# Kernel tuning notes

Hardware: AMD Instinct MI355X
Metric: run time of the kernel (lower is better)

Reference implementation:

```python
"""Hybrid bidirectional encoder trunk: DEPTH layers of parallel head groups.

Each layer: h = RMSNorm(x); one combined input projection h @ w_in is split into
three branches (bidirectional S5 state-space group, 2-D neighbourhood attention,
LongNet-style dilated sliding-window attention), each with its own SiLU gate path.
The gated branch outputs are concatenated over head groups and passed through a
single output projection, then added to the residual. A final RMSNorm follows.

Inputs:  x (BATCH, SEQ, D_MODEL) float32 plus per-layer parameters (leading DEPTH axis)
         and one T5 relative-position bias table shared by all layers.
Output:  (BATCH, SEQ, D_MODEL)
"""
import jax, jax.numpy as jnp
from jax import lax
import numpy as np

D_MODEL = 1024
BATCH = 4
SEQ = 4096
DEPTH = 2

HEAD_DIM = 64
W_SSM = 512
W_NA = 512
W_DIL = 512
MIX_WIDTH = W_SSM + W_NA + W_DIL
SSM_GROUP = 16
SSM_GROUPS = W_SSM // SSM_GROUP
SSM_STATE = 64
N_DIRS = 2
NA_HEADS = W_NA // HEAD_DIM
DIL_HEADS = W_DIL // HEAD_DIM
GRID_W = 64
NA_MAX_ROWS = 8
NA_COLS = 16
DIL_PATTERNS = ((128, 1), (512, 4), (2048, 16))
DIL_PAD = 1024
Q_BLOCK = 128
T5_BUCKETS = 32
T5_MAX_DIST = 1024
DT_MIN = 1e-3
DT_MAX = 1e-1
RMS_EPS = 1e-6
NEG_INF = -1e30
IN_COLS = 2 * W_SSM + 4 * W_NA + 4 * W_DIL
SPLIT_SIZES = (W_SSM, W_SSM, W_NA, W_NA, W_NA, W_NA, W_DIL, W_DIL, W_DIL, W_DIL)


def rmsnorm(x, g):
    xf = x.astype(jnp.float32)
    y = xf * lax.rsqrt(jnp.mean(xf * xf, axis=-1, keepdims=True) + RMS_EPS)
    return (y * g.astype(jnp.float32)).astype(x.dtype)


def _t5_bucket(rel):
    """T5 bidirectional relative-position bucket for static integer offsets (key - query)."""
    nb = T5_BUCKETS // 2
    max_exact = nb // 2
    n = np.abs(rel)
    large = max_exact + (np.log(np.maximum(n, 1) / max_exact) / np.log(T5_MAX_DIST / max_exact)
                         * (nb - max_exact)).astype(np.int32)
    large = np.minimum(large, nb - 1)
    return (np.where(rel > 0, nb, 0) + np.where(n < max_exact, n, large)).astype(np.int32)


def _ssm_combine(left, right):
    a_l, b_l = left
    a_r, b_r = right
    return a_r * a_l, a_r * b_l + b_r


def ssm_branch(xa, lam_re, lam_im, log_dt, b_re, b_im, c_re, c_im, d_skip, glu_w, glu_b):
    """Bidirectional S5: groups of 16 channels drive a 64-dim complex diagonal state (MIMO)."""
    f32 = jnp.float32
    bsz, s, _ = xa.shape
    u = xa.astype(f32).reshape(bsz, s, SSM_GROUPS, SSM_GROUP)
    y = d_skip.astype(f32).reshape(SSM_GROUPS, SSM_GROUP) * u
    for direction in range(N_DIRS):
        lam = lax.complex(lam_re[direction].astype(f32), lam_im[direction].astype(f32))
        dt = jnp.exp(log_dt[direction].astype(f32))[:, None]
        lam_bar = jnp.exp(lam * dt)
        b = lax.complex(b_re[direction].astype(f32), b_im[direction].astype(f32))
        b_bar = ((lam_bar - 1.0) / lam)[..., None] * b
        bu = jnp.einsum('gpc,bsgc->bsgp', b_bar, u)
        decay = jnp.broadcast_to(lam_bar, bu.shape)
        _, h = lax.associative_scan(_ssm_combine, (decay, bu), axis=1, reverse=(direction == 1))
        c = lax.complex(c_re[direction].astype(f32), c_im[direction].astype(f32))
        y = y + jnp.einsum('gcp,bsgp->bsgc', c, h).real
    y = y.reshape(bsz, s, W_SSM)
    g = jax.nn.gelu(y)
    out = g * jax.nn.sigmoid(g @ glu_w.astype(f32) + glu_b.astype(f32))
    return out.astype(xa.dtype)


def na_branch(q, k, v, rpb):
    """2-D neighbourhood attention over the (ROWS, GRID_W) token grid, window wr x NA_COLS."""
    bsz, s, _ = q.shape
    rows = s // GRID_W
    wr = min(NA_MAX_ROWS, rows)

    def heads(t):
        return t.reshape(bsz, rows, GRID_W, NA_HEADS, HEAD_DIM).transpose(0, 3, 1, 2, 4)

    q5 = heads(q) * (HEAD_DIM ** -0.5)
    k5 = heads(k)
    v5 = heads(v)
    j = np.arange(GRID_W)
    col_start = np.clip(j - NA_COLS // 2, 0, GRID_W - NA_COLS)
    col_idx = col_start[:, None] + np.arange(NA_COLS)[None, :]
    col_rel = col_idx - j[:, None] + (NA_COLS - 1)
    rpb_cols = rpb[:, :, col_rel]

    def row_fn(r):
        rs = jnp.clip(r - wr // 2, 0, rows - wr)
        qr = lax.dynamic_index_in_dim(q5, r, axis=2, keepdims=False)
        kr = lax.dynamic_slice_in_dim(k5, rs, wr, axis=2)[:, :, :, col_idx]
        vr = lax.dynamic_slice_in_dim(v5, rs, wr, axis=2)[:, :, :, col_idx]
        row_rel = rs + jnp.arange(wr) - r + (NA_MAX_ROWS - 1)
        bias = jnp.take(rpb_cols, row_rel, axis=1).transpose(0, 2, 1, 3)
        logits = jnp.einsum('bhjd,bhrjcd->bhjrc', qr, kr).astype(jnp.float32) + bias.astype(jnp.float32)
        p = jax.nn.softmax(logits.reshape(bsz, NA_HEADS, GRID_W, wr * NA_COLS), axis=-1)
        p = p.reshape(logits.shape).astype(v.dtype)
        return jnp.einsum('bhjrc,bhrjcd->bhjd', p, vr)

    out = lax.map(row_fn, jnp.arange(rows))
    return out.transpose(1, 0, 3, 2, 4).reshape(bsz, s, W_NA)


def dilated_branch(q, k, v, t5_bias):
    """Centred dilated sliding-window attention, patterns merged by softmax denominators."""
    bsz, s, _ = q.shape

    def heads(t):
        return t.reshape(bsz, s, DIL_HEADS, HEAD_DIM).transpose(0, 2, 1, 3)

    pad = ((0, 0), (0, 0), (DIL_PAD, DIL_PAD), (0, 0))
    qh = heads(q) * (HEAD_DIM ** -0.5)
    kp = jnp.pad(heads(k), pad)
    vp = jnp.pad(heads(v), pad)
    qi = np.arange(Q_BLOCK)
    patterns = []
    for w, d in DIL_PATTERNS:
        half = (w // 2) // d
        steps = np.arange(-half, half + 1)
        rel = d * steps
        bias = t5_bias[_t5_bucket(rel)].T
        idx = qi[:, None] + d * (steps + half)[None, :]
        patterns.append((d, half, rel, idx, bias))

    def block_fn(s0):
        qb = lax.dynamic_slice_in_dim(qh, s0, Q_BLOCK, axis=2)
        lses, outs = [], []
        for d, half, rel, idx, bias in patterns:
            seg_len = Q_BLOCK + 2 * half * d
            start = s0 + DIL_PAD - half * d
            kg = lax.dynamic_slice_in_dim(kp, start, seg_len, axis=2)[:, :, idx]
            vg = lax.dynamic_slice_in_dim(vp, start, seg_len, axis=2)[:, :, idx]
            logits = jnp.einsum('bhqd,bhqkd->bhqk', qb, kg).astype(jnp.float32) + bias[:, None, :].astype(jnp.float32)
            pos = s0 + qi[:, None] + rel[None, :]
            logits = jnp.where((pos >= 0) & (pos < s), logits, NEG_INF)
            m = jnp.max(logits, axis=-1, keepdims=True)
            p = jnp.exp(logits - m)
            den = jnp.sum(p, axis=-1, keepdims=True)
            outs.append(jnp.einsum('bhqk,bhqkd->bhqd', p, vg.astype(jnp.float32)) / den)
            lses.append(m + jnp.log(den))
        wts = jax.nn.softmax(jnp.stack(lses), axis=0)
        return jnp.sum(wts * jnp.stack(outs), axis=0).astype(q.dtype)

    out = lax.map(block_fn, jnp.arange(s // Q_BLOCK) * Q_BLOCK)
    return out.transpose(1, 0, 3, 2, 4).reshape(bsz, s, W_DIL)


def setup_inputs(seed: int = 0) -> dict:
    key = jax.random.key(seed)
    ks = jax.random.split(key, 20)
    f32 = jnp.float32
    G, P, C = SSM_GROUPS, SSM_STATE, SSM_GROUP
    nrm = lambda k, shape, sc: jax.random.normal(k, shape, f32) * sc
    lam_im_base = jnp.pi * jnp.arange(P, dtype=f32)
    return {
        "x": nrm(ks[0], (BATCH, SEQ, D_MODEL), 1.0),
        "norm_g": 1.0 + nrm(ks[1], (DEPTH, D_MODEL), 0.02),
        "w_in": nrm(ks[2], (DEPTH, D_MODEL, IN_COLS), D_MODEL ** -0.5),
        "w_out": nrm(ks[3], (DEPTH, MIX_WIDTH, D_MODEL), MIX_WIDTH ** -0.5),
        "ssm_lam_re": -0.5 + nrm(ks[4], (DEPTH, N_DIRS, G, P), 0.01),
        "ssm_lam_im": lam_im_base + nrm(ks[5], (DEPTH, N_DIRS, G, P), 0.01),
        "ssm_log_dt": jax.random.uniform(ks[6], (DEPTH, N_DIRS, G), f32, np.log(DT_MIN), np.log(DT_MAX)),
        "ssm_b_re": nrm(ks[7], (DEPTH, N_DIRS, G, P, C), (2 * C) ** -0.5),
        "ssm_b_im": nrm(ks[8], (DEPTH, N_DIRS, G, P, C), (2 * C) ** -0.5),
        "ssm_c_re": nrm(ks[9], (DEPTH, N_DIRS, G, C, P), P ** -0.5),
        "ssm_c_im": nrm(ks[10], (DEPTH, N_DIRS, G, C, P), P ** -0.5),
        "ssm_d": nrm(ks[11], (DEPTH, W_SSM), 1.0),
        "glu_w": nrm(ks[12], (DEPTH, W_SSM, W_SSM), W_SSM ** -0.5),
        "glu_b": nrm(ks[13], (DEPTH, W_SSM), 0.01),
        "na_rpb": nrm(ks[14], (DEPTH, NA_HEADS, 2 * NA_MAX_ROWS - 1, 2 * NA_COLS - 1), 0.1),
        "t5_bias": nrm(ks[15], (T5_BUCKETS, DIL_HEADS), 0.1),
        "final_g": 1.0 + nrm(ks[16], (D_MODEL,), 0.02),
    }


def reference(x, norm_g, w_in, w_out, ssm_lam_re, ssm_lam_im, ssm_log_dt, ssm_b_re, ssm_b_im,
              ssm_c_re, ssm_c_im, ssm_d, glu_w, glu_b, na_rpb, t5_bias, final_g):
    split_points = [int(v) for v in np.cumsum(SPLIT_SIZES)[:-1]]
    for l in range(DEPTH):
        h = rmsnorm(x, norm_g[l])
        proj = h @ w_in[l]
        xa, za, qb, kb, vb, zb, qc, kc, vc, zc = jnp.split(proj, split_points, axis=-1)
        ya = ssm_branch(xa, ssm_lam_re[l], ssm_lam_im[l], ssm_log_dt[l], ssm_b_re[l], ssm_b_im[l],
                        ssm_c_re[l], ssm_c_im[l], ssm_d[l], glu_w[l], glu_b[l]) * jax.nn.silu(za)
        yb = na_branch(qb, kb, vb, na_rpb[l]) * jax.nn.silu(zb)
        yc = dilated_branch(qc, kc, vc, t5_bias) * jax.nn.silu(zc)
        x = x + jnp.concatenate([ya, yb, yc], axis=-1) @ w_out[l]
    return rmsnorm(x, final_g)
```

## Files before the change

kernel.hip:

```cpp
#include <hip/hip_runtime.h>
#include <cstdio>
#include <cstdint>
#include <cmath>

typedef unsigned short bf16_t;

constexpr int NB = 4, SEQ = 4096, DM = 1024, NTOK = NB * SEQ, DEPTH = 2;
constexpr int IN_COLS = 5120, MIXW = 1536;
constexpr float RMS_EPS = 1e-6f;
constexpr int LCH = 16;
constexpr int NCHUNK = SEQ / LCH;
constexpr int NCHUNK_TOT = NB * NCHUNK;
constexpr int PLD = 4608;
constexpr int PC_ZA = 0, PC_QB = 512, PC_QC = 1024, PC_KB = 1536, PC_VB = 2048, PC_ZB = 2560, PC_KC = 3072, PC_VC = 3584, PC_ZC = 4096;
__host__ __device__ __forceinline__ int inproj_src_col(int n) {
    if (n < 512) return n;
    const int pc = n - 512, s = pc >> 9;
    const int seg = (s == 0) ? 1 : (s == 1) ? 2 : (s == 2) ? 6 : (s == 3) ? 3 : (s == 4) ? 4 : (s == 5) ? 5 : (s == 6) ? 7 : (s == 7) ? 8 : 9;
    return seg * 512 + (pc & 511);
}

constexpr size_t OFF_CTL = 0;
constexpr size_t OFF_SS = 1u << 20;
constexpr size_t OFF_PROJ = 2u << 20;
constexpr size_t SZ_PROJ = (size_t)NTOK * PLD * 2;
constexpr size_t OFF_XAG = OFF_PROJ + SZ_PROJ;
constexpr size_t SZ_XAG = (size_t)32 * NCHUNK_TOT * 512 * 2;
constexpr size_t OFF_XB = OFF_XAG + SZ_XAG;
constexpr size_t SZ_XB = (size_t)NTOK * DM * 2;
constexpr size_t OFF_G = OFF_XB + SZ_XB;
constexpr size_t SZ_G = (size_t)NTOK * 512 * 2;
constexpr size_t OFF_W = OFF_G + SZ_G;
constexpr size_t WS_NEED_NAIVE = OFF_W;

__host__ __device__ __forceinline__ unsigned f2bf(float f) { unsigned u = __builtin_bit_cast(unsigned, f); return (u + 0x7fffu + ((u >> 16) & 1u)) >> 16; }
__host__ __device__ __forceinline__ float bf2f(bf16_t b) { return __builtin_bit_cast(float, (unsigned)b << 16); }

__device__ __forceinline__ int hw_lane() { int r; asm volatile("v_mbcnt_lo_u32_b32 %0, -1, 0\n\tv_mbcnt_hi_u32_b32 %0, -1, %0" : "=v"(r)); return r; }
namespace pg8 {
#define PG8_LAS __attribute__((address_space(3)))
typedef short bf16x8 __attribute__((ext_vector_type(8)));
typedef float f32x4 __attribute__((ext_vector_type(4)));
typedef unsigned u32x4 __attribute__((ext_vector_type(4)));
typedef unsigned u32x2 __attribute__((ext_vector_type(2)));
constexpr int BM = 256, BK = 64, HALF = 128, HTB = HALF * BK * 2  , STAGE_BYTES = 8 * HTB, NXCD = 8, WGM = 8;

__host__ __device__ __forceinline__ int lds_byte(int r, int c) { const int st = (r >> 4) * 2 + (c >> 5), rr = r & 15, cc = c & 31, ob = rr * 64 + cc * 2; return st * 1024 + (ob ^ (((ob >> 9) & 1) << 5)); }
__host__ __device__ __forceinline__ void stage_rc(int b, int& R, int& C) { const int st = b / 1024, sb = b % 1024, swz = sb ^ (((sb >> 9) & 1) << 5); R = (st >> 1) * 16 + swz / 64; C = (st & 1) * 32 + (swz % 64) / 2; }
__host__ __device__ __forceinline__ int perm32(int rho) { const int n = rho >> 4, i = rho & 15; return 8 * (i >> 2) + 4 * n + (i & 3); }

struct Unit { int pm, pn, bz; };
struct Gemm { const bf16_t* A; const bf16_t* Bt; int lda, ldb, K; size_t a_bz, b_bz; };

struct StaticOrder {
    int nM, nN, nwg, G, c;
    __host__ __device__ void init(int M, int N, int G_, int c_) { nM = M / BM; nN = N / BM; nwg = nM * nN; G = G_; c = c_; }
    __host__ __device__ bool next(int i, Unit& u) const {
        const long L = (long)i * G + c; if (L >= nwg) return false;
        int wgid = (int)L; { const int q = nwg / NXCD, r = nwg % NXCD, xcd = wgid % NXCD, off = wgid / NXCD; wgid = (xcd < r ? xcd * (q + 1) : r * (q + 1) + (xcd - r) * q) + off; }
        const int nig = WGM * nN, gid = wgid / nig, fm = gid * WGM, gsz = (nM - fm) < WGM ? (nM - fm) : WGM;
        u.pm = fm + ((wgid % nig) % gsz); u.pn = (wgid % nig) / gsz; u.bz = 0; return true;
    }
};
struct BatchOrder {
    int nM, nwg, G, c;
    __host__ __device__ void init(int nM_, int nBatch, int G_, int c_) { nM = nM_; nwg = nM_ * nBatch; G = G_; c = c_; }
    __host__ __device__ bool next(int i, Unit& u) const {
        const long L = (long)i * G + c; if (L >= nwg) return false;
        u.bz = (int)L >> 2; u.pm = (int)L & 3; u.pn = 0; return true;
    }
};

__device__ __forceinline__ unsigned cvt_pk_bf16(float lo, float hi) { unsigned r; asm volatile("v_cvt_pk_bf16_f32 %0, %1, %2" : "=v"(r) : "v"(lo), "v"(hi)); return r; }
__device__ __forceinline__ u32x4 pack8(const f32x4 v0, const f32x4 v1) { u32x4 w; w.x = cvt_pk_bf16(v0[0], v0[1]); w.y = cvt_pk_bf16(v0[2], v0[3]); w.z = cvt_pk_bf16(v1[0], v1[1]); w.w = cvt_pk_bf16(v1[2], v1[3]); return w; }
__device__ __forceinline__ float bfl(unsigned w) { return __builtin_bit_cast(float, w << 16); }
__device__ __forceinline__ float bfh(unsigned w) { return __builtin_bit_cast(float, w & 0xffff0000u); }


struct EpiInProj {
    static constexpr bool PERM = true, AFTER_DRAIN = false;
    const float* sspart; bf16_t* proj; bf16_t* xag;
    __device__ __forceinline__ void operator()(const f32x4 (&acc)[2][2][4][2], const Unit& u, int wr, int wc, int fr, int fq) const {
        const int row0 = u.pm * BM + wr * 64 + fr, colt = u.pn * BM + wc * 32 + 8 * fq;
#pragma unroll
        for (int ai = 0; ai < 2; ++ai)
#pragma unroll
            for (int m = 0; m < 4; ++m) {
                const int row = row0 + ai * HALF + m * 16;
                const f32x4* sp = (const f32x4*)(sspart + (size_t)row * 16);
                const f32x4 s0 = sp[0], s1 = sp[1], s2 = sp[2], s3 = sp[3];
                const float ss = (((s0[0] + s0[1]) + (s0[2] + s0[3])) + ((s1[0] + s1[1]) + (s1[2] + s1[3]))) + (((s2[0] + s2[1]) + (s2[2] + s2[3])) + ((s3[0] + s3[1]) + (s3[2] + s3[3])));
                const float rinv = rsqrtf(ss * (1.0f / DM) + RMS_EPS);
#pragma unroll
                for (int bj = 0; bj < 2; ++bj) {
                    const int col = colt + bj * HALF;
                    const u32x4 w = pack8(acc[ai][bj][m][0] * rinv, acc[ai][bj][m][1] * rinv);
                    bf16_t* dst = (u.pn < 2) ? xag + ((size_t)(col >> 4) * NCHUNK_TOT + (row >> 4)) * 512 + (row & 15) * 16 + (col & 15)
                                             : proj + (size_t)row * PLD + (col - 512);
                    *(u32x4*)dst = w;
                }
                asm volatile("" ::: "memory");
            }
    }
};
struct EpiE {
    static constexpr bool PERM = true, AFTER_DRAIN = false;
    float* E;
    __device__ __forceinline__ void operator()(const f32x4 (&acc)[2][2][4][2], const Unit& u, int wr, int wc, int fr, int fq) const {
        const int row0 = u.pm * BM + wr * 64 + fr, colt = wc * 32 + 8 * fq;
#pragma unroll
        for (int ai = 0; ai < 2; ++ai)
#pragma unroll
            for (int m = 0; m < 4; ++m) {
                float* rp = E + ((size_t)u.bz * NCHUNK_TOT + row0 + ai * HALF + m * 16) * 256 + colt;
#pragma unroll
                for (int bj = 0; bj < 2; ++bj) { *(f32x4*)(rp + bj * HALF) = acc[ai][bj][m][0]; *(f32x4*)(rp + bj * HALF + 4) = acc[ai][bj][m][1]; }
                asm volatile("" ::: "memory");
            }
    }
};
struct EpiY {
    static constexpr bool PERM = true, AFTER_DRAIN = false;
    bf16_t* G;
    __device__ __forceinline__ static float gelu(float y) {
        const float a = 0.7978845608028654f * (y + 0.044715f * y * y * y);
        return y * __builtin_amdgcn_rcpf(1.0f + __builtin_amdgcn_exp2f(-2.885390081777927f * a));
    }
    __device__ __forceinline__ void operator()(const f32x4 (&acc)[2][2][4][2], const Unit& u, int wr, int wc, int fr, int fq) const {
        const int row0 = u.pm * BM + wr * 64 + fr, colt = wc * 32 + 8 * fq;
#pragma unroll
        for (int ai = 0; ai < 2; ++ai)
#pragma unroll
            for (int m = 0; m < 4; ++m) {
                const int n = row0 + ai * HALF + m * 16;
#pragma unroll
                for (int bj = 0; bj < 2; ++bj) {
                    const int col = colt + bj * HALF, t = col >> 4, c0 = col & 15;
                    f32x4 v0 = acc[ai][bj][m][0], v1 = acc[ai][bj][m][1];
#pragma unroll
                    for (int e = 0; e < 4; ++e) { v0[e] = gelu(v0[e]); v1[e] = gelu(v1[e]); }
                    *(u32x4*)(G + ((size_t)n * 16 + t) * 512 + u.bz * 16 + c0) = pack8(v0, v1);
                }
                asm volatile("" ::: "memory");
            }
    }
};
struct EpiGlu {
    static constexpr bool PERM = true, AFTER_DRAIN = false;
    const bf16_t* G; const float* bias; bf16_t* proj;
    __device__ __forceinline__ static float sig(float v) { return __builtin_amdgcn_rcpf(1.0f + __builtin_amdgcn_exp2f(-1.4426950408889634f * v)); }
    __device__ __forceinline__ void operator()(const f32x4 (&acc)[2][2][4][2], const Unit& u, int wr, int wc, int fr, int fq) const {
        const int row0 = u.pm * BM + wr * 64 + fr, colt = u.pn * BM + wc * 32 + 8 * fq;
#pragma unroll
        for (int bj = 0; bj < 2; ++bj) {
            const int col = colt + bj * HALF;
            const f32x4 b0 = *(const f32x4*)(bias + col), b1 = *(const f32x4*)(bias + col + 4);
#pragma unroll
            for (int ai = 0; ai < 2; ++ai)
#pragma unroll
                for (int m = 0; m < 4; ++m) {
                    const int row = row0 + ai * HALF + m * 16;
                    const u32x4 gg = *(const u32x4*)(G + (size_t)row * 512 + col);
                    bf16_t* zp = proj + (size_t)row * PLD + PC_ZA + col;
                    const u32x4 zz = *(const u32x4*)zp;
                    const f32x4 a0 = acc[ai][bj][m][0] + b0, a1 = acc[ai][bj][m][1] + b1;
                    f32x4 o0, o1;
#pragma unroll
                    for (int e = 0; e < 4; ++e) {
                        const unsigned gw0 = gg[e >> 1], zw0 = zz[e >> 1], gw1 = gg[2 + (e >> 1)], zw1 = zz[2 + (e >> 1)];
                        const float g0 = (e & 1) ? bfh(gw0) : bfl(gw0), z0 = (e & 1) ? bfh(zw0) : bfl(zw0);
                        const float g1 = (e & 1) ? bfh(gw1) : bfl(gw1), z1 = (e & 1) ? bfh(zw1) : bfl(zw1);
                        o0[e] = g0 * sig(a0[e]) * (z0 * sig(z0)); o1[e] = g1 * sig(a1[e]) * (z1 * sig(z1));
                    }
                    *(u32x4*)zp = pack8(o0, o1);
                    asm volatile("" ::: "memory");
                }
        }
    }
};
struct EpiOutProj {
    static constexpr bool PERM = true, AFTER_DRAIN = false;
    const float* xold; float* xout; bf16_t* xb; float* sspart; int write_xb;
    __device__ __forceinline__ void operator()(const f32x4 (&acc)[2][2][4][2], const Unit& u, int wr, int wc, int fr, int fq) const {
        const int row0 = u.pm * BM + wr * 64 + fr, colt = u.pn * BM + wc * 32 + 8 * fq;
#pragma unroll
        for (int ai = 0; ai < 2; ++ai)
#pragma unroll
            for (int m = 0; m < 4; ++m) {
                const int row = row0 + ai * HALF + m * 16;
                float ssl = 0.f;
#pragma unroll
                for (int bj = 0; bj < 2; ++bj) {
                    const size_t off = (size_t)row * DM + colt + bj * HALF;
                    const f32x4 n0 = *(const f32x4*)(xold + off) + acc[ai][bj][m][0], n1 = *(const f32x4*)(xold + off + 4) + acc[ai][bj][m][1];
                    *(f32x4*)(xout + off) = n0; *(f32x4*)(xout + off + 4) = n1;
                    if (write_xb) *(u32x4*)(xb + off) = pack8(n0, n1);
                    ssl += ((n0[0] * n0[0] + n0[1] * n0[1]) + (n0[2] * n0[2] + n0[3] * n0[3])) + ((n1[0] * n1[0] + n1[1] * n1[1]) + (n1[2] * n1[2] + n1[3] * n1[3]));
                }
                ssl += __shfl_xor(ssl, 16); ssl += __shfl_xor(ssl, 32);
                if (fq == 0) sspart[(size_t)row * 16 + u.pn * 4 + wc] = ssl;
                asm volatile("" ::: "memory");
            }
    }
};

template <class Epi, class Sched, bool ALIGN_EPI = true>
__device__ __forceinline__ void gemm_phase(PG8_LAS unsigned char* lds, const Gemm g, const Sched& S, const Epi& E, int wave_s) {
    int tid = wave_s * 64 + hw_lane(); asm volatile("" : "+v"(tid));
    const int wid = __builtin_amdgcn_readfirstlane(tid >> 6), lane = tid & 63, wr = wid >> 2, wc = wid & 3, fr = lane & 15, fq = lane >> 4;
    int K = g.K; asm volatile("" : "+s"(K));
    const int nt = K / BK;
    unsigned voffA[2], voffB[2];
#pragma unroll
    for (int i = 0; i < 2; ++i) { int R, C; stage_rc(tid * 16 + i * 8192, R, C); const int Rb = Epi::PERM ? ((R & ~31) + perm32(R & 31)) : R;
        voffA[i] = (unsigned)(R * g.lda + C) * 2u; voffB[i] = (unsigned)(Rb * g.ldb + C) * 2u; }
    const size_t kstep = (size_t)(BK * 2);
    const size_t hstepA = (size_t)HALF * g.lda * 2, hstepB = (size_t)HALF * g.ldb * 2;
    const unsigned ldsw = (unsigned)wid * 1024u;
    const int aoff = lds_byte(wr * 64 + fr, fq * 8), boff = lds_byte(wc * 32 + fr, fq * 8);
#define PG8_SA(b, h) (((b) * 2 + (h)) * HTB)
#define PG8_SB(b, h) ((4 + (b) * 2 + (h)) * HTB)
#define PG8_STAGE(bufoff, gbase, voff) do { _Pragma("unroll") for (int _i = 0; _i < 2; ++_i) \
        __builtin_amdgcn_global_load_lds((const unsigned*)((const char*)(gbase) + (voff)[_i]), (PG8_LAS unsigned*)(lds + (bufoff) + ldsw + _i * 8192), 16, 0, 0); } while (0)
#define PG8_LDA(dst, b, h) do { _Pragma("unroll") for (int m = 0; m < 4; ++m) _Pragma("unroll") for (int k = 0; k < 2; ++k) dst[m][k] = *(const PG8_LAS bf16x8*)(lds + PG8_SA(b, h) + aoff + m * 2048 + k * 1024); } while (0)
#define PG8_LDB(dst, b, h) do { _Pragma("unroll") for (int n = 0; n < 2; ++n) _Pragma("unroll") for (int k = 0; k < 2; ++k) dst[n][k] = *(const PG8_LAS bf16x8*)(lds + PG8_SB(b, h) + boff + n * 2048 + k * 1024); } while (0)
#define PG8_MMA(ai, bj, At, Bt) do { __builtin_amdgcn_s_setprio(1); _Pragma("unroll") for (int m = 0; m < 4; ++m) _Pragma("unroll") for (int n = 0; n < 2; ++n) _Pragma("unroll") for (int k = 0; k < 2; ++k) \
        acc[ai][bj][m][n] = __builtin_amdgcn_mfma_f32_16x16x32_bf16(Bt[n][k], At[m][k], acc[ai][bj][m][n], 0, 0, 0); __builtin_amdgcn_s_setprio(0); } while (0)
#define PG8_WAIT_V(n) asm volatile("s_waitcnt vmcnt(" #n ")" ::: "memory")
#define PG8_WAIT_L(n) asm volatile("s_waitcnt lgkmcnt(" #n ")" ::: "memory")
#define PG8_BAR __builtin_amdgcn_s_barrier()
#define PG8_SCHED __builtin_amdgcn_sched_barrier(0)
#define PG8_ABASE(u) ((const char*)g.A + ((size_t)(u).bz * g.a_bz + (size_t)(u).pm * BM * g.lda) * 2)
#define PG8_BBASE(u) ((const char*)g.Bt + ((size_t)(u).bz * g.b_bz + (size_t)(u).pn * BM * g.ldb) * 2)
    Unit cur, nxt; int ui = 0;
    if (!S.next(0, cur)) return;
    f32x4 acc[2][2][4][2];
#pragma unroll
    for (int a = 0; a < 2; ++a)
#pragma unroll
        for (int b = 0; b < 2; ++b)
#pragma unroll
            for (int m = 0; m < 4; ++m)
#pragma unroll
                for (int n = 0; n < 2; ++n) acc[a][b][m][n] = (f32x4){0.f, 0.f, 0.f, 0.f};
    bf16x8 At[4][2], B0[2][2], B1[2][2];
    const char* cA = PG8_ABASE(cur); const char* cB = PG8_BBASE(cur);
    PG8_STAGE(PG8_SB(0, 0), cB, voffB); PG8_STAGE(PG8_SB(0, 1), cB + hstepB, voffB); PG8_STAGE(PG8_SA(0, 0), cA, voffA); PG8_STAGE(PG8_SA(0, 1), cA + hstepA, voffA);
    if (wr == 1) PG8_BAR;
    PG8_WAIT_V(2); PG8_BAR;
    PG8_STAGE(PG8_SB(1, 0), cB + kstep, voffB); PG8_STAGE(PG8_SA(1, 0), cA + kstep, voffA); PG8_STAGE(PG8_SB(1, 1), cB + hstepB + kstep, voffB);
    PG8_WAIT_V(6); PG8_BAR;
    for (;;) {
        const bool has_next = S.next(ui + 1, nxt);
        const char* nA = has_next ? PG8_ABASE(nxt) : cA; const char* nB = has_next ? PG8_BBASE(nxt) : cB;
        for (int t = 0; t < nt; t += 2) {
            const bool last = (t == nt - 2);
            const char* a1 = cA + (size_t)(t + 1) * kstep;
            const char* a2 = last ? nA : cA + (size_t)(t + 2) * kstep; const char* b2 = last ? nB : cB + (size_t)(t + 2) * kstep;
            const char* a3 = a2 + kstep; const char* b3 = b2 + kstep;
            PG8_LDB(B0, 0, 0); PG8_LDB(B1, 0, 1); PG8_SCHED; PG8_LDA(At, 0, 0); PG8_STAGE(PG8_SA(1, 1), a1 + hstepA, voffA);
            PG8_WAIT_V(8); PG8_WAIT_L(0); PG8_BAR; PG8_MMA(0, 0, At, B0); PG8_MMA(0, 1, At, B1); PG8_BAR; PG8_SCHED;
            PG8_LDA(At, 0, 1); PG8_STAGE(PG8_SB(0, 0), b2, voffB); PG8_STAGE(PG8_SB(0, 1), b2 + hstepB, voffB); PG8_STAGE(PG8_SA(0, 0), a2, voffA);
            PG8_WAIT_V(8); PG8_WAIT_L(0); PG8_BAR; PG8_MMA(1, 0, At, B0); PG8_MMA(1, 1, At, B1); PG8_BAR; PG8_SCHED;
            PG8_LDB(B0, 1, 0); PG8_LDB(B1, 1, 1); PG8_SCHED; PG8_LDA(At, 1, 0); PG8_STAGE(PG8_SA(0, 1), a2 + hstepA, voffA);
            PG8_WAIT_V(8); PG8_WAIT_L(0); PG8_BAR; PG8_MMA(0, 0, At, B0); PG8_MMA(0, 1, At, B1); PG8_BAR; PG8_SCHED;
            PG8_LDA(At, 1, 1); PG8_STAGE(PG8_SB(1, 0), b3, voffB); PG8_STAGE(PG8_SB(1, 1), b3 + hstepB, voffB); PG8_STAGE(PG8_SA(1, 0), a3, voffA);
            PG8_WAIT_V(8); PG8_WAIT_L(0); PG8_BAR; PG8_MMA(1, 0, At, B0); PG8_MMA(1, 1, At, B1); PG8_BAR; PG8_SCHED;
        }
        if constexpr (ALIGN_EPI) { if (wr == 0) PG8_BAR; }
        E(acc, cur, wr, wc, fr, fq);
        if (!has_next) break;
#pragma unroll
        for (int a = 0; a < 2; ++a)
#pragma unroll
            for (int b = 0; b < 2; ++b)
#pragma unroll
                for (int m = 0; m < 4; ++m)
#pragma unroll
                    for (int n = 0; n < 2; ++n) acc[a][b][m][n] = (f32x4){0.f, 0.f, 0.f, 0.f};
        cur = nxt; cA = nA; cB = nB; ++ui;
        if constexpr (ALIGN_EPI) { if (wr == 1) PG8_BAR; }
    }
    PG8_WAIT_V(0);
    if constexpr (!ALIGN_EPI) { if (wr == 0) PG8_BAR; }
    PG8_BAR;
#undef PG8_SA
#undef PG8_SB
#undef PG8_STAGE
#undef PG8_LDA
#undef PG8_LDB
#undef PG8_MMA
#undef PG8_WAIT_V
#undef PG8_WAIT_L
#undef PG8_BAR
#undef PG8_SCHED
#undef PG8_ABASE
#undef PG8_BBASE
}
}
namespace att {
#define LAS __attribute__((address_space(3)))
typedef short bf16x8 __attribute__((ext_vector_type(8)));
typedef short s16x4 __attribute__((ext_vector_type(4)));
typedef float f32x4 __attribute__((ext_vector_type(4)));
typedef unsigned u32x4 __attribute__((ext_vector_type(4)));
typedef unsigned u32x2 __attribute__((ext_vector_type(2)));
typedef float f32x2_t __attribute__((ext_vector_type(2)));
typedef __bf16 bf16x2_t __attribute__((ext_vector_type(2)));
constexpr int VROW = 160;
constexpr int VTILE = 32 * VROW;
constexpr int WAVE_LDS = 2 * VTILE;
constexpr float C2 = 0.125f * 1.4426950408889634f;
constexpr float NEG = -1e30f, MFLOOR = -1e20f, THR = 8.0f;
constexpr int TBW = 640, TBOFF = 240;
constexpr int T5TB_F = 8 * 3 * TBW, T5S_F = 8 * 4 * TBW, RPBS_F = 2 * 4 * 8 * 15 * 64;

__device__ __forceinline__ unsigned cvtpk(float lo, float hi) { f32x2_t v = {lo, hi}; bf16x2_t b = __builtin_convertvector(v, bf16x2_t); return __builtin_bit_cast(unsigned, b); }
__device__ __forceinline__ s16x4 vtr(LAS const char* p) { typedef short v4i16_t __attribute__((ext_vector_type(4))); return __builtin_bit_cast(s16x4, __builtin_amdgcn_ds_read_tr16_b64_v4i16((LAS v4i16_t*)p)); }

__device__ __forceinline__ float max3f(float a, float b, float c) { float r; asm("v_max3_f32 %0, %1, %2, %3" : "=v"(r) : "v"(a), "v"(b), "v"(c)); return r; }
__device__ __forceinline__ float max2f(float a, float b) { float r; asm("v_max_f32_e32 %0, %1, %2" : "=v"(r) : "v"(a), "v"(b)); return r; }
struct State { float m, l; f32x4 acc[4]; };
struct Stage { bf16x8 k00, k01, k10, k11; u32x4 v0, v1, v2, v3; };
struct Bias { f32x4 b0, b1; };

__device__ __forceinline__ void softmax_pv(State& st, f32x4 t0, f32x4 t1, LAS const char* vt, int lane) {
    const float mloc = max2f(max3f(max3f(t0[0], t0[1], t0[2]), t0[3], t1[0]), max3f(t1[1], t1[2], t1[3]));
    if (__builtin_amdgcn_ballot_w64(mloc > st.m + THR) != 0ull) {
        float mx = max2f(mloc, __shfl_xor(mloc, 16)); mx = max2f(mx, __shfl_xor(mx, 32));
        const float mn = max2f(st.m, mx);
        const float alpha = __builtin_amdgcn_exp2f(st.m - mn);
        st.m = mn; st.l *= alpha;
#pragma unroll
        for (int mt = 0; mt < 4; ++mt) st.acc[mt] = st.acc[mt] * alpha;
    }
    const float mn = st.m;
    f32x4 p0, p1;
#pragma unroll
    for (int e = 0; e < 4; ++e) { p0[e] = __builtin_amdgcn_exp2f(t0[e] - mn); p1[e] = __builtin_amdgcn_exp2f(t1[e] - mn); }
    st.l += (((p0[0] + p0[1]) + (p0[2] + p0[3])) + ((p1[0] + p1[1]) + (p1[2] + p1[3])));
    u32x4 pw; pw.x = cvtpk(p0[0], p0[1]); pw.y = cvtpk(p0[2], p0[3]); pw.z = cvtpk(p1[0], p1[1]); pw.w = cvtpk(p1[2], p1[3]);
    const bf16x8 pb = __builtin_bit_cast(bf16x8, pw);
    const int g = lane >> 4, qq = (lane & 15) >> 2, pp = lane & 3;
    LAS const char* vb = vt + (4 * g + qq) * VROW + pp * 8;
#pragma unroll
    for (int mt = 0; mt < 4; ++mt) {
        const s16x4 lo = vtr(vb + mt * 32), hi = vtr(vb + 16 * VROW + mt * 32);
        const bf16x8 av = (bf16x8){lo[0], lo[1], lo[2], lo[3], hi[0], hi[1], hi[2], hi[3]};
        st.acc[mt] = __builtin_amdgcn_mfma_f32_16x16x32_bf16(av, pb, st.acc[mt], 0, 0, 0);
    }
}
__device__ __forceinline__ void write_v(const Stage& s, LAS char* vt, int lane) {
    LAS char* vw = vt + (lane >> 1) * VROW + (lane & 1) * 64;
    *(LAS u32x4*)vw = s.v0; *(LAS u32x4*)(vw + 16) = s.v1; *(LAS u32x4*)(vw + 32) = s.v2; *(LAS u32x4*)(vw + 48) = s.v3;
}
__device__ __forceinline__ void qk(const Stage& s, const Bias& bs, bf16x8 bq0, bf16x8 bq1, f32x4& t0, f32x4& t1) {
    f32x4 s0 = (f32x4){0.f, 0.f, 0.f, 0.f}, s1 = s0;
    s0 = __builtin_amdgcn_mfma_f32_16x16x32_bf16(s.k00, bq0, s0, 0, 0, 0); s0 = __builtin_amdgcn_mfma_f32_16x16x32_bf16(s.k01, bq1, s0, 0, 0, 0);
    s1 = __builtin_amdgcn_mfma_f32_16x16x32_bf16(s.k10, bq0, s1, 0, 0, 0); s1 = __builtin_amdgcn_mfma_f32_16x16x32_bf16(s.k11, bq1, s1, 0, 0, 0);
    t0 = s0 * C2 + bs.b0; t1 = s1 * C2 + bs.b1;
}

__device__ __forceinline__ void finish(State& st, bf16_t* outp  , const bf16_t* zp, int lane) {
    float l = st.l; l += __shfl_xor(l, 16); l += __shfl_xor(l, 32);
    const float rl = 1.0f / l;
    const int g = lane >> 4;
#pragma unroll
    for (int mt = 0; mt < 4; ++mt) {
        const u32x2 zz = *(const u32x2*)(zp + mt * 16 + 4 * g);
        float o[4];
#pragma unroll
        for (int e = 0; e < 4; ++e) {
            const unsigned zw = zz[e >> 1]; const float z = (e & 1) ? __builtin_bit_cast(float, zw & 0xffff0000u) : __builtin_bit_cast(float, zw << 16);
            const float sz = z * __builtin_amdgcn_rcpf(1.0f + __builtin_amdgcn_exp2f(-1.4426950408889634f * z));
            o[e] = st.acc[mt][e] * rl * sz;
        }
        u32x2 w; w.x = cvtpk(o[0], o[1]); w.y = cvtpk(o[2], o[3]);
        *(u32x2*)(outp + mt * 16 + 4 * g) = w;
    }
}

template <int V = 0>
__device__ __forceinline__ void dil_task(bf16_t* proj, const float* tbl, int task, LAS char* vbuf, int lane, bf16_t* dry = nullptr) {
    const int r = task & 15, qb = (task >> 4) & 15, h = (task >> 8) & 7, b = task >> 11;
    const int q = lane & 15, g = lane >> 4;
    const int qr = qb * 256 + r;
    bf16_t* pb_ = proj + (size_t)b * SEQ * PLD;
    const bf16_t* qp = pb_ + (size_t)(qr + 16 * q) * PLD + PC_QC + h * 64 + g * 8;
    const bf16x8 bq0 = *(const bf16x8*)qp, bq1 = *(const bf16x8*)(qp + 32);
    const char* kbase = (const char*)(pb_ + PC_KC + h * 64);
    const char* vbase = (const char*)(pb_ + PC_VC + h * 64);
    const unsigned klane = (unsigned)g * 16u, vlane = (unsigned)(lane & 1) * 64u;
    const int sv = lane >> 1;
    State st; st.m = MFLOOR; st.l = 0.f;
#pragma unroll
    for (int mt = 0; mt < 4; ++mt) st.acc[mt] = (f32x4){0.f, 0.f, 0.f, 0.f};
    const float* tb0 = tbl + T5TB_F + ((size_t)h * 4 + (q & 3)) * TBW + TBOFF + 4 * g - (q & ~3);
    const float* tb1 = tbl + ((size_t)h * 3 + 1) * TBW + TBOFF + 4 * g - 4 * q;
    const float* tb2 = tbl + ((size_t)h * 3 + 2) * TBW + TBOFF + 4 * g - 16 * q;

#define DIL_PARAMS(ks, d, pat, ul0) const int pat = ((ks) >= 5) + ((ks) >= 11), d = 16 >> (2 * pat), ul0 = ((ks) - (5 * pat + (pat >> 1))) * 32;
    auto issue = [&](int ks, Stage& s) {
        if (V == 1 && ks > 2) return;
        DIL_PARAMS(ks, d, pat, ul0);
        const int pbase = qr + d * (ul0 - 64);
        int p0 = pbase + d * q, p1 = p0 + 16 * d, pv = pbase + d * sv;
        p0 = p0 < 0 ? 0 : (p0 > SEQ - 1 ? SEQ - 1 : p0); p1 = p1 < 0 ? 0 : (p1 > SEQ - 1 ? SEQ - 1 : p1); pv = pv < 0 ? 0 : (pv > SEQ - 1 ? SEQ - 1 : pv);
        const char* ka = kbase + ((unsigned)p0 * (unsigned)(PLD * 2) + klane); const char* kb = kbase + ((unsigned)p1 * (unsigned)(PLD * 2) + klane);
        const char* va = vbase + ((unsigned)pv * (unsigned)(PLD * 2) + vlane);
        if (V != 4 && V != 5) { s.k00 = *(const bf16x8*)ka; s.k01 = *(const bf16x8*)(ka + 64); s.k10 = *(const bf16x8*)kb; s.k11 = *(const bf16x8*)(kb + 64); }
        if (V != 3 && V != 5) { s.v0 = *(const u32x4*)va; s.v1 = *(const u32x4*)(va + 16); s.v2 = *(const u32x4*)(va + 32); s.v3 = *(const u32x4*)(va + 48); }
    };
    auto issue_b = [&](int ks, Bias& bs) {
        if (V == 1 && ks > 1) return;
        if (V == 3 || V == 4) return;
        DIL_PARAMS(ks, d, pat, ul0); (void)d;
        const float* tp = (pat == 0 ? tb0 : (pat == 1 ? tb1 : tb2)) + ul0;
        bs.b0 = *(const f32x4*)tp; bs.b1 = *(const f32x4*)(tp + 16);
    };
    auto compute = [&](int ks, const Stage& s, const Bias& bs) {
        if (V == 3) { asm volatile("" :: "v"(s.k00), "v"(s.k01), "v"(s.k10), "v"(s.k11)); return; }
        if (V == 4) { asm volatile("" :: "v"(s.v0), "v"(s.v1), "v"(s.v2), "v"(s.v3)); return; }
        if (V == 5) { asm volatile("" :: "v"(bs.b0), "v"(bs.b1)); return; }
        if (V == 2) { asm volatile("" :: "v"(s.k00), "v"(s.k01), "v"(s.k10), "v"(s.k11), "v"(s.v0), "v"(s.v1), "v"(s.v2), "v"(s.v3), "v"(bs.b0), "v"(bs.b1)); return; }
        LAS char* vt = vbuf + (ks & 1) * VTILE;
        write_v(s, vt, lane);
        f32x4 t0, t1; qk(s, bs, bq0, bq1, t0, t1);
        {
            DIL_PARAMS(ks, d, pat, ul0); (void)pat;
            const int pbase = qr + d * (ul0 - 64);
            if (pbase < 0 || pbase + 31 * d > SEQ - 1) {
                const int pk = pbase + d * 4 * g;
#pragma unroll
                for (int x = 0; x < 4; ++x) { if ((unsigned)(pk + d * x) >= (unsigned)SEQ) t0[x] = NEG; if ((unsigned)(pk + d * (16 + x)) >= (unsigned)SEQ) t1[x] = NEG; }
            }
        }
        softmax_pv(st, t0, t1, vt, lane);
    };
    Stage A, B, C, D;
    Bias X, Y;
    issue(0, A); issue(1, B); issue(2, C); issue_b(0, X);
#pragma unroll 1
    for (int ks = 0; ks < 20; ks += 4) {
        issue(ks + 3, D); issue_b(ks + 1, Y); compute(ks, A, X);
        issue(ks + 4, A); issue_b(ks + 2, X); compute(ks + 1, B, Y);
        issue(ks + 5, B); issue_b(ks + 3, Y); compute(ks + 2, C, X);
        issue(ks + 6, C); issue_b(ks + 4, X); compute(ks + 3, D, Y);
    }
    issue_b(21, Y); compute(20, A, X); issue_b(22, X); compute(21, B, Y); compute(22, C, X);
#undef DIL_PARAMS
    bf16_t* outp = dry ? dry + ((size_t)task * 16 + q) * 64 : pb_ + (size_t)(qr + 16 * q) * PLD + PC_QC + h * 64;
    finish(st, outp, pb_ + (size_t)(qr + 16 * q) * PLD + PC_ZC + h * 64, lane);
}

__device__ __forceinline__ void na_task(bf16_t* proj, const float* rpbs, int task, LAS char* vbuf, int lane, bf16_t* dry = nullptr) {
    const int jt = task & 3, r = (task >> 2) & 63, h = (task >> 8) & 7, b = task >> 11;
    const int q = lane & 15, g = lane >> 4;
    const int j0 = 16 * jt, j = j0 + q;
    int w0 = j0 - 8; w0 = w0 < 0 ? 0 : (w0 > 32 ? 32 : w0);
    int rs = r - 4; rs = rs < 0 ? 0 : (rs > 56 ? 56 : rs);
    int cs = j - 8; cs = cs < 0 ? 0 : (cs > 48 ? 48 : cs);
    bf16_t* pb_ = proj + (size_t)b * SEQ * PLD;
    const size_t tq = (size_t)(r * 64 + j);
    const bf16_t* qp = pb_ + tq * PLD + PC_QB + h * 64 + g * 8;
    const bf16x8 bq0 = *(const bf16x8*)qp, bq1 = *(const bf16x8*)(qp + 32);
    const char* kbase = (const char*)(pb_ + (size_t)(rs * 64 + w0) * PLD + PC_KB + h * 64);
    const char* vbase = (const char*)(pb_ + (size_t)(rs * 64 + w0) * PLD + PC_VB + h * 64);
    const int sv = lane >> 1;
    const unsigned koff = (unsigned)q * (unsigned)(PLD * 2) + (unsigned)g * 16u, voff = (unsigned)sv * (unsigned)(PLD * 2) + (unsigned)(lane & 1) * 64u;
    const int col = w0 - j + 32, c4 = col & 3;
    const float* tb = rpbs + (((size_t)c4 * 8 + h) * 15 + (rs - r + 7)) * 64 + (col - c4) + 4 * g;
    State st; st.m = MFLOOR; st.l = 0.f;
#pragma unroll
    for (int mt = 0; mt < 4; ++mt) st.acc[mt] = (f32x4){0.f, 0.f, 0.f, 0.f};
    const int kc0 = w0 + 4 * g - cs;
    auto issue = [&](int ks, Stage& s) {
        const char* ka = kbase + (size_t)ks * (64 * PLD * 2) + koff; const char* kb = ka + 16 * PLD * 2; const char* va = vbase + (size_t)ks * (64 * PLD * 2) + voff;
        s.k00 = *(const bf16x8*)ka; s.k01 = *(const bf16x8*)(ka + 64); s.k10 = *(const bf16x8*)kb; s.k11 = *(const bf16x8*)(kb + 64);
        s.v0 = *(const u32x4*)va; s.v1 = *(const u32x4*)(va + 16); s.v2 = *(const u32x4*)(va + 32); s.v3 = *(const u32x4*)(va + 48);
    };
    auto issue_b = [&](int ks, Bias& bs) { const float* tp = tb + ks * 64; bs.b0 = *(const f32x4*)tp; bs.b1 = *(const f32x4*)(tp + 16); };
    auto compute = [&](int ks, const Stage& s, const Bias& bs) {
        LAS char* vt = vbuf + (ks & 1) * VTILE;
        write_v(s, vt, lane);
        f32x4 t0, t1; qk(s, bs, bq0, bq1, t0, t1);
#pragma unroll
        for (int x = 0; x < 4; ++x) { if ((unsigned)(kc0 + x) >= 16u) t0[x] = NEG; if ((unsigned)(kc0 + 16 + x) >= 16u) t1[x] = NEG; }
        softmax_pv(st, t0, t1, vt, lane);
    };
    Stage A, B, C, D;
    Bias X, Y;
    issue(0, A); issue(1, B); issue(2, C); issue_b(0, X);
    issue(3, D); issue_b(1, Y); compute(0, A, X);
    issue(4, A); issue_b(2, X); compute(1, B, Y);
    issue(5, B); issue_b(3, Y); compute(2, C, X);
    issue(6, C); issue_b(4, X); compute(3, D, Y);
    issue(7, D); issue_b(5, Y); compute(4, A, X);
    issue_b(6, X); compute(5, B, Y); issue_b(7, Y); compute(6, C, X); compute(7, D, Y);
    finish(st, dry ? dry + ((size_t)task * 16 + q) * 64 : pb_ + tq * PLD + PC_QB + h * 64, pb_ + tq * PLD + PC_ZB + h * 64, lane);
}

constexpr int NA_IMG = 480 * 128;
__device__ __forceinline__ int fK(int kidx) { return (kidx >> 1) & 7; }
__device__ __forceinline__ int fV(int kidx) { return ((kidx >> 1) & 3) * 2; }
__device__ __forceinline__ void na_block_task(bf16_t* proj, const float* rpbs, int bt, LAS char* lds, int lane, int wave) {
    asm volatile("" : "+v"(lane));
    const int jt = bt & 3, rb = (bt >> 2) & 7, h = (bt >> 5) & 7, b = bt >> 8;
    const int r0 = 8 * rb, j0 = 16 * jt;
    int w0 = j0 - 8; w0 = w0 < 0 ? 0 : (w0 > 32 ? 32 : w0);
    int Rb = r0 - 4; Rb = Rb < 0 ? 0 : Rb;
    int Re = r0 + 3; Re = Re > 56 ? 56 : Re; Re += 8;
    const int nins = (Re - Rb) * 4;
    bf16_t* pb_ = proj + (size_t)b * SEQ * PLD;
    LAS char* Kimg = lds; LAS char* Vimg = lds + NA_IMG;
    {
        const int kl = lane >> 3, c = lane & 7;
        for (int ii = wave; ii < nins; ii += 8) {
            const int key = 8 * ii + kl, rl = key >> 5, col = key & 31;
            const bf16_t* row = pb_ + (size_t)((Rb + rl) * 64 + w0 + col) * PLD + h * 64;
            __builtin_amdgcn_global_load_lds((const unsigned*)(row + PC_KB + ((c ^ fK(key)) * 8)), (LAS unsigned*)(Kimg + ii * 1024), 16, 0, 0);
            __builtin_amdgcn_global_load_lds((const unsigned*)(row + PC_VB + ((c ^ fV(key)) * 8)), (LAS unsigned*)(Vimg + ii * 1024), 16, 0, 0);
        }
    }
    const int q = lane & 15, g = lane >> 4, qq = q >> 2, pp = lane & 3;
    const int r = r0 + wave, j = j0 + q;
    int rs = r - 4; rs = rs < 0 ? 0 : (rs > 56 ? 56 : rs);
    int cs = j - 8; cs = cs < 0 ? 0 : (cs > 48 ? 48 : cs);
    const size_t tq = (size_t)(r * 64 + j);
    const bf16_t* qp = pb_ + tq * PLD + PC_QB + h * 64 + g * 8;
    const bf16x8 bq0 = *(const bf16x8*)qp, bq1 = *(const bf16x8*)(qp + 32);
    const int col = w0 - j + 32, c4 = col & 3;
    const float* tb = rpbs + (((size_t)c4 * 8 + h) * 15 + (rs - r + 7)) * 64 + (col - c4) + 4 * g;
    const int kc0 = w0 + 4 * g - cs;
    State st; st.m = MFLOOR; st.l = 0.f;
#pragma unroll
    for (int mt = 0; mt < 4; ++mt) st.acc[mt] = (f32x4){0.f, 0.f, 0.f, 0.f};
    Bias bs; bs.b0 = *(const f32x4*)tb; bs.b1 = *(const f32x4*)(tb + 16);
    __syncthreads();
    const int kbase = (rs - Rb) * 32;
#pragma unroll 1
    for (int ks = 0; ks < 8; ++ks) {
        Bias nb = bs; if (ks + 1 < 8) { const float* tp = tb + (ks + 1) * 64; nb.b0 = *(const f32x4*)tp; nb.b1 = *(const f32x4*)(tp + 16); }
        const int k0 = kbase + ks * 32 + q, k1 = k0 + 16;
        const bf16x8 a00 = *(LAS const bf16x8*)(Kimg + k0 * 128 + ((g ^ fK(k0)) * 16)), a01 = *(LAS const bf16x8*)(Kimg + k0 * 128 + (((4 + g) ^ fK(k0)) * 16));
        const bf16x8 a10 = *(LAS const bf16x8*)(Kimg + k1 * 128 + ((g ^ fK(k1)) * 16)), a11 = *(LAS const bf16x8*)(Kimg + k1 * 128 + (((4 + g) ^ fK(k1)) * 16));
        f32x4 s0 = (f32x4){0.f, 0.f, 0.f, 0.f}, s1 = s0;
        s0 = __builtin_amdgcn_mfma_f32_16x16x32_bf16(a00, bq0, s0, 0, 0, 0); s0 = __builtin_amdgcn_mfma_f32_16x16x32_bf16(a01, bq1, s0, 0, 0, 0);
        s1 = __builtin_amdgcn_mfma_f32_16x16x32_bf16(a10, bq0, s1, 0, 0, 0); s1 = __builtin_amdgcn_mfma_f32_16x16x32_bf16(a11, bq1, s1, 0, 0, 0);
        f32x4 t0 = s0 * C2 + bs.b0, t1 = s1 * C2 + bs.b1;
#pragma unroll
        for (int x = 0; x < 4; ++x) { if ((unsigned)(kc0 + x) >= 16u) t0[x] = NEG; if ((unsigned)(kc0 + 16 + x) >= 16u) t1[x] = NEG; }
        const float mloc = max2f(max3f(max3f(t0[0], t0[1], t0[2]), t0[3], t1[0]), max3f(t1[1], t1[2], t1[3]));
        if (__builtin_amdgcn_ballot_w64(mloc > st.m + THR) != 0ull) {
            float mx = max2f(mloc, __shfl_xor(mloc, 16)); mx = max2f(mx, __shfl_xor(mx, 32));
            const float mn = max2f(st.m, mx); const float alpha = __builtin_amdgcn_exp2f(st.m - mn);
            st.m = mn; st.l *= alpha;
#pragma unroll
            for (int mt = 0; mt < 4; ++mt) st.acc[mt] = st.acc[mt] * alpha;
        }
        const float mn = st.m; f32x4 p0, p1;
#pragma unroll
        for (int e = 0; e < 4; ++e) { p0[e] = __builtin_amdgcn_exp2f(t0[e] - mn); p1[e] = __builtin_amdgcn_exp2f(t1[e] - mn); }
        st.l += (((p0[0] + p0[1]) + (p0[2] + p0[3])) + ((p1[0] + p1[1]) + (p1[2] + p1[3])));
        u32x4 pw; pw.x = cvtpk(p0[0], p0[1]); pw.y = cvtpk(p0[2], p0[3]); pw.z = cvtpk(p1[0], p1[1]); pw.w = cvtpk(p1[2], p1[3]);
        const bf16x8 pb = __builtin_bit_cast(bf16x8, pw);
        const int v0k = kbase + ks * 32 + 4 * g + qq, v1k = v0k + 16;
        LAS const char* vr0 = Vimg + v0k * 128 + (pp & 1) * 8; LAS const char* vr1 = Vimg + v1k * 128 + (pp & 1) * 8;
        const int f0 = fV(v0k), f1 = fV(v1k), ch = pp >> 1;
#pragma unroll
        for (int mt = 0; mt < 4; ++mt) {
            const s16x4 lo = vtr(vr0 + (((mt * 2 + ch) ^ f0) * 16)), hi = vtr(vr1 + (((mt * 2 + ch) ^ f1) * 16));
            const bf16x8 av = (bf16x8){lo[0], lo[1], lo[2], lo[3], hi[0], hi[1], hi[2], hi[3]};
            st.acc[mt] = __builtin_amdgcn_mfma_f32_16x16x32_bf16(av, pb, st.acc[mt], 0, 0, 0);
        }
        bs = nb;
    }
    finish(st, pb_ + tq * PLD + PC_QB + h * 64, pb_ + tq * PLD + PC_ZB + h * 64, lane);
    __syncthreads();
}

constexpr int DIL_IMG = 400 * 128;
struct QF { bf16x8 q0, q1; };
__device__ __forceinline__ void lds_step(State& st, const QF& qf, LAS const char* Kimg, LAS const char* Vimg, int k0, int v0k, const Bias& bs, bool needm, int pk, int d, int lane) {
    const int g = lane >> 4, pp = lane & 3; const int k1 = k0 + 16, v1k = v0k + 16;
    const bf16x8 a00 = *(LAS const bf16x8*)(Kimg + k0 * 128 + ((g ^ fK(k0)) * 16)), a01 = *(LAS const bf16x8*)(Kimg + k0 * 128 + (((4 + g) ^ fK(k0)) * 16));
    const bf16x8 a10 = *(LAS const bf16x8*)(Kimg + k1 * 128 + ((g ^ fK(k1)) * 16)), a11 = *(LAS const bf16x8*)(Kimg + k1 * 128 + (((4 + g) ^ fK(k1)) * 16));
    f32x4 s0 = (f32x4){0.f, 0.f, 0.f, 0.f}, s1 = s0;
    s0 = __builtin_amdgcn_mfma_f32_16x16x32_bf16(a00, qf.q0, s0, 0, 0, 0); s0 = __builtin_amdgcn_mfma_f32_16x16x32_bf16(a01, qf.q1, s0, 0, 0, 0);
    s1 = __builtin_amdgcn_mfma_f32_16x16x32_bf16(a10, qf.q0, s1, 0, 0, 0); s1 = __builtin_amdgcn_mfma_f32_16x16x32_bf16(a11, qf.q1, s1, 0, 0, 0);
    f32x4 t0 = s0 * C2 + bs.b0, t1 = s1 * C2 + bs.b1;
    if (needm) {
#pragma unroll
        for (int x = 0; x < 4; ++x) { if ((unsigned)(pk + d * x) >= (unsigned)SEQ) t0[x] = NEG; if ((unsigned)(pk + d * (16 + x)) >= (unsigned)SEQ) t1[x] = NEG; }
    }
    const float mloc = max2f(max3f(max3f(t0[0], t0[1], t0[2]), t0[3], t1[0]), max3f(t1[1], t1[2], t1[3]));
    if (__builtin_amdgcn_ballot_w64(mloc > st.m + THR) != 0ull) {
        float mx = max2f(mloc, __shfl_xor(mloc, 16)); mx = max2f(mx, __shfl_xor(mx, 32));
        const float mn = max2f(st.m, mx); const float alpha = __builtin_amdgcn_exp2f(st.m - mn);
        st.m = mn; st.l *= alpha;
#pragma unroll
        for (int mt = 0; mt < 4; ++mt) st.acc[mt] = st.acc[mt] * alpha;
    }
    const float mn = st.m; f32x4 p0, p1;
#pragma unroll
    for (int e = 0; e < 4; ++e) { p0[e] = __builtin_amdgcn_exp2f(t0[e] - mn); p1[e] = __builtin_amdgcn_exp2f(t1[e] - mn); }
    st.l += (((p0[0] + p0[1]) + (p0[2] + p0[3])) + ((p1[0] + p1[1]) + (p1[2] + p1[3])));
    u32x4 pw; pw.x = cvtpk(p0[0], p0[1]); pw.y = cvtpk(p0[2], p0[3]); pw.z = cvtpk(p1[0], p1[1]); pw.w = cvtpk(p1[2], p1[3]);
    const bf16x8 pb = __builtin_bit_cast(bf16x8, pw);
    LAS const char* vr0 = Vimg + v0k * 128 + (pp & 1) * 8; LAS const char* vr1 = Vimg + v1k * 128 + (pp & 1) * 8;
    const int f0 = fV(v0k), f1 = fV(v1k), ch = pp >> 1;
#pragma unroll
    for (int mt = 0; mt < 4; ++mt) {
        const s16x4 lo = vtr(vr0 + (((mt * 2 + ch) ^ f0) * 16)), hi = vtr(vr1 + (((mt * 2 + ch) ^ f1) * 16));
        const bf16x8 av = (bf16x8){lo[0], lo[1], lo[2], lo[3], hi[0], hi[1], hi[2], hi[3]};
        st.acc[mt] = __builtin_amdgcn_mfma_f32_16x16x32_bf16(av, pb, st.acc[mt], 0, 0, 0);
    }
}
template <class PF>
__device__ __forceinline__ void stage_keys(bf16_t* pb_, int h, int kcol, int vcol, int nkeys, PF posfn, LAS char* Kimg, LAS char* Vimg, int lane, int wave) {
    const int kl = lane >> 3, c = lane & 7;
    for (int ii = wave; ii < nkeys / 8; ii += 8) {
        const int key = 8 * ii + kl; int pos = posfn(key); pos = pos < 0 ? 0 : (pos > SEQ - 1 ? SEQ - 1 : pos);
        const bf16_t* row = pb_ + (size_t)pos * PLD + h * 64;
        __builtin_amdgcn_global_load_lds((const unsigned*)(row + kcol + ((c ^ fK(key)) * 8)), (LAS unsigned*)(Kimg + ii * 1024), 16, 0, 0);
        __builtin_amdgcn_global_load_lds((const unsigned*)(row + vcol + ((c ^ fV(key)) * 8)), (LAS unsigned*)(Vimg + ii * 1024), 16, 0, 0);
    }
}
__device__ __forceinline__ void dil_block_task(bf16_t* proj, const float* tbl, int bt, LAS char* lds, int lane, int wave) {
    asm volatile("" : "+v"(lane));
    const int qb = bt & 15, h = (bt >> 4) & 7, b = bt >> 7;
    const int q = lane & 15, g = lane >> 4, qq = q >> 2;
    const int q0 = qb * 256;
    const int ra = 4 * (wave >> 1) + (wave & 1), rb = ra + 2;
    bf16_t* pb_ = proj + (size_t)b * SEQ * PLD;
    LAS char* Kimg = lds; LAS char* Vimg = lds + DIL_IMG;
    stage_keys(pb_, h, PC_KC, PC_VC, 400, [&](int k) { return q0 - 64 + k; }, Kimg, Vimg, lane, wave);
    QF qa, qbf;
    { const bf16_t* qp = pb_ + (size_t)(q0 + ra + 16 * q) * PLD + PC_QC + h * 64 + g * 8; qa.q0 = *(const bf16x8*)qp; qa.q1 = *(const bf16x8*)(qp + 32);
      qp += 2 * PLD; qbf.q0 = *(const bf16x8*)qp; qbf.q1 = *(const bf16x8*)(qp + 32); }
    State sa, sb; sa.m = MFLOOR; sa.l = 0.f; sb.m = MFLOOR; sb.l = 0.f;
#pragma unroll
    for (int mt = 0; mt < 4; ++mt) { sa.acc[mt] = (f32x4){0.f, 0.f, 0.f, 0.f}; sb.acc[mt] = (f32x4){0.f, 0.f, 0.f, 0.f}; }
    const unsigned to2 = (unsigned)((h * 3 + 2) * TBW + TBOFF + 4 * g - 16 * q);
    __syncthreads();
    {
        const bool needm = (q0 - 64 < 0) || (q0 + 15 + 383 - 64 > SEQ - 1);
#pragma unroll 1
        for (int ks = 0; ks < 12; ++ks) {
            Bias bs; bs.b0 = *(const f32x4*)(tbl + (to2 + (unsigned)(ks * 32))); bs.b1 = *(const f32x4*)(tbl + (to2 + (unsigned)(ks * 32 + 16)));
            const int u0 = ks * 32;
            lds_step(sa, qa, Kimg, Vimg, u0 + ra + q, u0 + ra + 4 * g + qq, bs, needm, q0 + ra + u0 - 64 + 4 * g, 1, lane);
            lds_step(sb, qbf, Kimg, Vimg, u0 + rb + q, u0 + rb + 4 * g + qq, bs, needm, q0 + rb + u0 - 64 + 4 * g, 1, lane);
        }
    }
    __syncthreads();
    asm volatile("" : "+v"(lane));
#pragma unroll 1
    for (int t = 0; t < 2; ++t) {
        const int q = lane & 15, g = lane >> 4, qq = q >> 2;
        const unsigned to1 = (unsigned)((h * 3 + 1) * TBW + TBOFF + 4 * g - 4 * q);
        const int c0 = 2 * t;
        stage_keys(pb_, h, PC_KC, PC_VC, 392, [&](int k) { const int cl = k >= 196 ? 1 : 0; return q0 - 256 + c0 + cl + 4 * (k - 196 * cl); }, Kimg, Vimg, lane, wave);
        const int r = t == 0 ? ra : rb, cl = r & 1, kb = cl * 196 + (r >> 2);
        const bool needm = (q0 - 256 < 0) || (q0 + 15 + 4 * 127 > SEQ - 1);
        __syncthreads();
#pragma unroll 1
        for (int ks = 0; ks < 6; ++ks) {
            Bias bs; bs.b0 = *(const f32x4*)(tbl + (to1 + (unsigned)(ks * 32))); bs.b1 = *(const f32x4*)(tbl + (to1 + (unsigned)(ks * 32 + 16)));
            const int u0 = ks * 32;
            if (t == 0) lds_step(sa, qa, Kimg, Vimg, kb + u0 + q, kb + u0 + 4 * g + qq, bs, needm, q0 + r + 4 * (u0 - 64 + 4 * g), 4, lane);
            else        lds_step(sb, qbf, Kimg, Vimg, kb + u0 + q, kb + u0 + 4 * g + qq, bs, needm, q0 + r + 4 * (u0 - 64 + 4 * g), 4, lane);
        }
        __syncthreads();
    }
    asm volatile("" : "+v"(lane));
    LAS char* vbuf = lds + wave * WAVE_LDS;
    { const int q = lane & 15, g = lane >> 4;
    const char* kbase = (const char*)(pb_ + PC_KC + h * 64); const char* vbase = (const char*)(pb_ + PC_VC + h * 64);
    const unsigned klane = (unsigned)g * 16u, vlane = (unsigned)(lane & 1) * 64u; const int sv = lane >> 1;
    const unsigned to0 = (unsigned)(T5TB_F + (h * 4 + (q & 3)) * TBW + TBOFF + 4 * g - (q & ~3));
#pragma unroll 1
    for (int t = 0; t < 2; ++t) {
        const int qr = q0 + (t == 0 ? ra : rb);
        auto issue = [&](int ks, Stage& s, Bias& bsn) {
            const int pbase = qr + 16 * (ks * 32 - 64);
            int p0 = pbase + 16 * q, p1 = p0 + 256, pv = pbase + 16 * sv;
            p0 = p0 < 0 ? 0 : (p0 > SEQ - 1 ? SEQ - 1 : p0); p1 = p1 < 0 ? 0 : (p1 > SEQ - 1 ? SEQ - 1 : p1); pv = pv < 0 ? 0 : (pv > SEQ - 1 ? SEQ - 1 : pv);
            const char* ka = kbase + ((unsigned)p0 * (unsigned)(PLD * 2) + klane); const char* kb2 = kbase + ((unsigned)p1 * (unsigned)(PLD * 2) + klane);
            const char* va = vbase + ((unsigned)pv * (unsigned)(PLD * 2) + vlane);
            s.k00 = *(const bf16x8*)ka; s.k01 = *(const bf16x8*)(ka + 64); s.k10 = *(const bf16x8*)kb2; s.k11 = *(const bf16x8*)(kb2 + 64);
            s.v0 = *(const u32x4*)va; s.v1 = *(const u32x4*)(va + 16); s.v2 = *(const u32x4*)(va + 32); s.v3 = *(const u32x4*)(va + 48);
            bsn.b0 = *(const f32x4*)(tbl + (to0 + (unsigned)(ks * 32))); bsn.b1 = *(const f32x4*)(tbl + (to0 + (unsigned)(ks * 32 + 16)));
        };
        auto compute = [&](int ks, const Stage& s, const Bias& bsn, State& st, const QF& qf) {
            LAS char* vt = vbuf + (ks & 1) * VTILE;
            write_v(s, vt, lane);
            f32x4 t0, t1; qk(s, bsn, qf.q0, qf.q1, t0, t1);
            const int pbase = qr + 16 * (ks * 32 - 64);
            if (pbase < 0 || pbase + 31 * 16 > SEQ - 1) {
                const int pk = pbase + 64 * g;
#pragma unroll
                for (int x = 0; x < 4; ++x) { if ((unsigned)(pk + 16 * x) >= (unsigned)SEQ) t0[x] = NEG; if ((unsigned)(pk + 16 * (16 + x)) >= (unsigned)SEQ) t1[x] = NEG; }
            }
            softmax_pv(st, t0, t1, vt, lane);
        };
        Stage A, B; Bias X, Y;
        issue(0, A, X); issue(1, B, Y);
        if (t == 0) { compute(0, A, X, sa, qa); issue(2, A, X); compute(1, B, Y, sa, qa); issue(3, B, Y); compute(2, A, X, sa, qa); issue(4, A, X); compute(3, B, Y, sa, qa); compute(4, A, X, sa, qa); }
        else        { compute(0, A, X, sb, qbf); issue(2, A, X); compute(1, B, Y, sb, qbf); issue(3, B, Y); compute(2, A, X, sb, qbf); issue(4, A, X); compute(3, B, Y, sb, qbf); compute(4, A, X, sb, qbf); }
    }
    }
    asm volatile("" : "+v"(lane));
    { const int q = lane & 15;
    finish(sa, pb_ + (size_t)(q0 + ra + 16 * q) * PLD + PC_QC + h * 64, pb_ + (size_t)(q0 + ra + 16 * q) * PLD + PC_ZC + h * 64, lane);
    finish(sb, pb_ + (size_t)(q0 + rb + 16 * q) * PLD + PC_QC + h * 64, pb_ + (size_t)(q0 + rb + 16 * q) * PLD + PC_ZC + h * 64, lane); }
    __syncthreads();
}
#undef LAS
}
constexpr int NWAVES = 8;
#define GAS __attribute__((address_space(1)))
#define LAS __attribute__((address_space(3)))
typedef unsigned v4u __attribute__((ext_vector_type(4)));
typedef float f32x4 __attribute__((ext_vector_type(4)));
typedef GAS unsigned gu32;
#define RLX_AGENT __ATOMIC_RELAXED, __HIP_MEMORY_SCOPE_AGENT

constexpr size_t SZ_WINT = (size_t)IN_COLS * DM * 2, SZ_WOUTT = (size_t)DM * MIXW * 2, SZ_GLUT = 512 * 512 * 2, SZ_TM = (size_t)32 * 256 * 512 * 2, SZ_MS = (size_t)32 * 256 * 256 * 2;
constexpr size_t OFF_WOUTT0 = OFF_W, OFF_WOUTT1 = OFF_WOUTT0 + SZ_WOUTT, OFF_WINT1 = OFF_WOUTT1 + SZ_WOUTT, OFF_GLUT1 = OFF_WINT1 + SZ_WINT, OFF_TM1 = OFF_GLUT1 + SZ_GLUT, OFF_MS1 = OFF_TM1 + SZ_TM;
constexpr size_t WS_NEED = OFF_MS1 + SZ_MS;
constexpr size_t DO_WINT0 = 0, DO_GLUT0 = DO_WINT0 + SZ_WINT, DO_TM0 = DO_GLUT0 + SZ_GLUT, DO_MS0 = DO_TM0 + SZ_TM;
static_assert(DO_MS0 + SZ_MS <= (size_t)NTOK * DM * 4, "layer-0 tables fit in d_out");
static_assert(WS_NEED <= (size_t)256 * 1024 * 1024, "workspace map fits 256 MiB");
constexpr size_t CTL_ZERO_BYTES = 262144;
constexpr int CW_BAR = 1024;
constexpr int CW_WORK = 256;
constexpr size_t OFF_T5TB = 524288;
constexpr size_t OFF_RPBS = OFF_T5TB + (size_t)(att::T5TB_F + att::T5S_F) * 4;
static_assert(OFF_RPBS + (size_t)att::RPBS_F * 4 <= OFF_SS, "small tables fit in the control MiB");

constexpr int RING_BYTES = 131072;
constexpr int MISC_OFF = RING_BYTES;
constexpr int LDS_BYTES = 147456;
static_assert(NWAVES * att::WAVE_LDS <= RING_BYTES && 2 * att::NA_IMG <= RING_BYTES && 2 * att::DIL_IMG <= RING_BYTES, "attention LDS");

#define XB_TMO      128
#define XB_XCNT(j)  (256  + 64 * (j))
#define XB_XSUB(j)  (1280 + 64 * (j))
#define XB_XGEN(j)  (2304 + 64 * (j))
#define XB_TOP      3328
#define XB_TOPGEN   3392
#define XCD_BAR_WORDS 3456
#define XB_SPIN_CAP (1u << 18)
__device__ __forceinline__ unsigned xb_ld(unsigned* p)              { return __hip_atomic_load(p, __ATOMIC_RELAXED, __HIP_MEMORY_SCOPE_AGENT); }
__device__ __forceinline__ unsigned xb_add(unsigned* p, unsigned v) { return __hip_atomic_fetch_add(p, v, __ATOMIC_RELAXED, __HIP_MEMORY_SCOPE_AGENT); }
__device__ __forceinline__ unsigned xb_xcc_id() { return (unsigned)__builtin_amdgcn_s_getreg((3 << 11) | 20) & 0xFu; }
#define XB_SPIN(cond, bar) do { unsigned _sp = 0; while (cond) { __builtin_amdgcn_s_sleep(1); \
    if ((++_sp & 255u) == 0u) { if (xb_ld(&(bar)[XB_TMO])) break; if (_sp > XB_SPIN_CAP) { atomicAdd(&(bar)[XB_TMO], 1u); break; } } } } while (0)
struct XcdBarrier { unsigned* bar; unsigned x; volatile LAS unsigned* st; };
__device__ __forceinline__ XcdBarrier xcd_barrier_post(unsigned* bar, volatile LAS unsigned* st, int wave_s) {
    XcdBarrier b; b.bar = bar; b.x = xb_xcc_id(); b.st = st;
    if (wave_s == 0 && hw_lane() == 0) (void)xb_add(&bar[XB_XCNT(b.x)], 1u);
    return b;
}
__device__ __forceinline__ void xcd_barrier_complete(unsigned* bar, unsigned x, unsigned& nloc, unsigned& nx) {
    const unsigned G = gridDim.x * gridDim.y * gridDim.z;
    unsigned sum, cnt, mine, sp = 0u;
    for (;;) {
        sum = 0u; cnt = 0u; mine = 0u;
#pragma unroll
        for (unsigned j = 0; j < 16; ++j) { const unsigned c = xb_ld(&bar[XB_XCNT(j)]); sum += c; cnt += (c > 0u) ? 1u : 0u; mine = (j == x) ? c : mine; }
        if (sum == G) break;
        __builtin_amdgcn_s_sleep(1);
        if ((++sp & 255u) == 0u) { if (xb_ld(&bar[XB_TMO])) break; if (sp > XB_SPIN_CAP) { atomicAdd(&bar[XB_TMO], 1u); break; } }
    }
    nloc = mine > 0u ? mine : 1u; nx = cnt > 0u ? cnt : 1u;
}
__device__ __forceinline__ void xcd_barrier(const XcdBarrier& b, int wave_s) {
    asm volatile("s_waitcnt vmcnt(0)" ::: "memory");
    __syncthreads();
    if (wave_s == 0 && hw_lane() == 0) {
        unsigned* bar = b.bar;
        __builtin_amdgcn_s_waitcnt(0);
        unsigned nloc = b.st[0], nx = b.st[1];
        if (nloc == 0u) { xcd_barrier_complete(bar, b.x, nloc, nx); b.st[0] = nloc; b.st[1] = nx; }
        const unsigned old = xb_add(&bar[XB_XSUB(b.x)], 1u);
        const unsigned gen = old / nloc;
        if (old + 1u == (gen + 1u) * nloc) {
            __builtin_amdgcn_fence(__ATOMIC_RELEASE, "agent");
            asm volatile("s_waitcnt vmcnt(0)" ::: "memory");
            const unsigned og = xb_add(&bar[XB_TOP], 1u);
            const unsigned tg = og / nx;
            if (og + 1u == (tg + 1u) * nx) xb_add(&bar[XB_TOPGEN], 1u);
            else XB_SPIN(xb_ld(&bar[XB_TOPGEN]) == tg, bar);
            __builtin_amdgcn_fence(__ATOMIC_ACQUIRE, "agent");
            xb_add(&bar[XB_XGEN(b.x)], 1u);
            asm volatile("s_waitcnt vmcnt(0)" ::: "memory");
        } else {
            XB_SPIN(xb_ld(&bar[XB_XGEN(b.x)]) == gen, bar);
            __builtin_amdgcn_fence(__ATOMIC_ACQUIRE, "agent");
            asm volatile("s_waitcnt vmcnt(0)" ::: "memory");
        }
    }
    __syncthreads();
}

struct Args { const float* in[17]; float* out; unsigned char* ws; int ph_lo, ph_hi; int li, skip; };

__device__ __forceinline__ float wave_sum(float v) {
#pragma unroll
    for (int o = 1; o < 64; o <<= 1) v += __shfl_xor(v, o);
    return v;
}
__device__ __forceinline__ unsigned pk2(float lo, float hi) { return f2bf(lo) | (f2bf(hi) << 16); }

__device__ __forceinline__ void p0_transpose_item(const float* W, int K, int Nsrc, bf16_t* WT, int k0, int n0s, int n0d, const float* kscale, LAS float* scr, int lane) {
    float tv[32];
#pragma unroll
    for (int i = 0; i < 32; ++i) { const int kk = 2 * i + (lane >> 5); tv[i] = W[(size_t)(k0 + kk) * Nsrc + n0s + (lane & 31)]; }
    const float ksc = kscale ? kscale[k0 + lane] : 1.f;
#pragma unroll
    for (int i = 0; i < 32; ++i) { const int kk = 2 * i + (lane >> 5); scr[kk * 33 + (lane & 31)] = tv[i] * __shfl(ksc, kk); }
    asm volatile("s_waitcnt lgkmcnt(0)" ::: "memory");
    const int c = lane & 7;
#pragma unroll
    for (int j = 0; j < 4; ++j) { const int n = (lane >> 3) + 8 * j; const LAS float* s = scr + (8 * c) * 33 + n;
        v4u o; o.x = pk2(s[0 * 33], s[1 * 33]); o.y = pk2(s[2 * 33], s[3 * 33]); o.z = pk2(s[4 * 33], s[5 * 33]); o.w = pk2(s[6 * 33], s[7 * 33]);
        *(v4u*)(WT + (size_t)(n0d + n) * K + k0 + 8 * c) = o; }
    asm volatile("s_waitcnt lgkmcnt(0)" ::: "memory");
}
__device__ __forceinline__ void p0_xrow(const float* xrow, bf16_t* orow, float* ssrow, int lane) {
    const f32x4* xr = (const f32x4*)xrow + lane;
    f32x4 v[4]; float s = 0.f;
#pragma unroll
    for (int j = 0; j < 4; ++j) { v[j] = xr[64 * j]; s += (v[j].x * v[j].x + v[j].y * v[j].y) + (v[j].z * v[j].z + v[j].w * v[j].w); }
    s = wave_sum(s);
    unsigned long long* o8 = (unsigned long long*)orow + lane;
#pragma unroll
    for (int j = 0; j < 4; ++j) o8[64 * j] = (unsigned long long)pk2(v[j].x, v[j].y) | ((unsigned long long)pk2(v[j].z, v[j].w) << 32);
    if (lane < 16) ssrow[lane] = lane == 0 ? s : 0.f;
}
__device__ __forceinline__ int t5_bucket_dev(int rel) {
    const int n = rel < 0 ? -rel : rel;
    const int large = 8 + (n >= 15) + (n >= 27) + (n >= 50) + (n >= 91) + (n >= 166) + (n >= 305) + (n >= 559);
    return (rel > 0 ? 16 : 0) + (n < 8 ? n : large);
}
__device__ __forceinline__ void p0_ssm_tables(const Args& a, int l, int g, int d, bf16_t* TM, bf16_t* Ms, LAS float* scr, int wave_s) {
    int tid = wave_s * 64 + hw_lane(); asm volatile("" : "+v"(tid));
    LAS float* pw = scr;
    LAS float* fc = pw + 64 * 17 * 2;
    LAS float* Cc = fc + 2 * 64 * 2;
    LAS float* Bb = Cc + 2048;
    LAS float* C2 = Bb + 2048;
    LAS float* B2 = C2 + 2048;
    LAS float* Kt = B2 + 2048;
    const float* lam_re = a.in[4]; const float* lam_im = a.in[5]; const float* log_dt = a.in[6];
    const float* b_re = a.in[7]; const float* b_im = a.in[8]; const float* c_re = a.in[9]; const float* c_im = a.in[10]; const float* dskip = a.in[11];
    const int pg = (l * 2 + d) * 32 + g, pg2 = (l * 2 + (1 - d)) * 32 + g;
    if (tid < 128) {
        const int o = tid >> 6, p = tid & 63, pgx = o == 0 ? pg : pg2;
        const float lre = lam_re[pgx * 64 + p], lim = lam_im[pgx * 64 + p], dt = expf(log_dt[pgx]);
        const float er = expf(lre * dt), lbr = er * cosf(lim * dt), lbi = er * sinf(lim * dt);
        const float nr = lbr - 1.f, ni = lbi, den = lre * lre + lim * lim;
        fc[(o * 64 + p) * 2] = (nr * lre + ni * lim) / den; fc[(o * 64 + p) * 2 + 1] = (ni * lre - nr * lim) / den;
        if (o == 0) { float wr = 1.f, wi = 0.f;
            for (int k = 0; k <= 16; ++k) { pw[(p * 17 + k) * 2] = wr; pw[(p * 17 + k) * 2 + 1] = wi; const float t = wr * lbr - wi * lbi; wi = wr * lbi + wi * lbr; wr = t; } }
    }
    __syncthreads();
    for (int i = tid; i < 1024; i += NWAVES * 64) {
        Cc[i * 2] = c_re[(size_t)pg * 1024 + i]; Cc[i * 2 + 1] = c_im[(size_t)pg * 1024 + i];
        { const int p = i >> 4; const float br = b_re[(size_t)pg * 1024 + i], bi = b_im[(size_t)pg * 1024 + i], fr = fc[p * 2], fi = fc[p * 2 + 1];
          Bb[i * 2] = fr * br - fi * bi; Bb[i * 2 + 1] = fr * bi + fi * br; }
        if (d == 0) {
            C2[i * 2] = c_re[(size_t)pg2 * 1024 + i]; C2[i * 2 + 1] = c_im[(size_t)pg2 * 1024 + i];
            const int p = i >> 4; const float br = b_re[(size_t)pg2 * 1024 + i], bi = b_im[(size_t)pg2 * 1024 + i], fr = fc[(64 + p) * 2], fi = fc[(64 + p) * 2 + 1];
            B2[i * 2] = fr * br - fi * bi; B2[i * 2 + 1] = fr * bi + fi * br; }
    }
    __syncthreads();
    {
        const int kh = tid >> 8, c = (tid >> 4) & 15, cp = tid & 15;
        float Kk[8];
#pragma unroll
        for (int k = 0; k < 8; ++k) Kk[k] = 0.f;
        float k0o = 0.f;
#pragma unroll 2
        for (int p = 0; p < 64; ++p) {
            const float Cr = Cc[(c * 64 + p) * 2], Ci = Cc[(c * 64 + p) * 2 + 1], br = Bb[(p * 16 + cp) * 2], bi = Bb[(p * 16 + cp) * 2 + 1];
            const LAS float* pwp = pw + (p * 17 + kh * 8) * 2;
#pragma unroll
            for (int k = 0; k < 8; ++k) { const float pr = pwp[2 * k], pi = pwp[2 * k + 1]; const float wr = Cr * pr - Ci * pi, wi = Cr * pi + Ci * pr; Kk[k] += wr * br - wi * bi; }
            if (d == 0 && kh == 0) k0o += C2[(c * 64 + p) * 2] * B2[(p * 16 + cp) * 2] - C2[(c * 64 + p) * 2 + 1] * B2[(p * 16 + cp) * 2 + 1];
        }
#pragma unroll
        for (int k = 0; k < 8; ++k) Kt[(kh * 8 + k) * 256 + c * 16 + cp] = Kk[k];
        if (d == 0 && kh == 0) Kt[16 * 256 + c * 16 + cp] = k0o;
    }
    __syncthreads();
    for (int idx = tid; idx < 256 * 128; idx += NWAVES * 64) {
        const int row = idx >> 7, col = (idx & 127) * 2, t = row >> 4, cc = row & 15, s_ = col >> 4, c2 = col & 15;
        const int k = d == 0 ? t - s_ : s_ - t;
        if (k < 0 || (d == 1 && k == 0)) continue;
        float v0 = Kt[k * 256 + cc * 16 + c2], v1 = Kt[k * 256 + cc * 16 + c2 + 1];
        if (k == 0) { v0 += Kt[16 * 256 + cc * 16 + c2]; v1 += Kt[16 * 256 + cc * 16 + c2 + 1];
            const float dd = dskip[l * 512 + g * 16 + cc]; if (c2 == cc) v0 += dd; if (c2 + 1 == cc) v1 += dd; }
        *(unsigned*)(TM + (size_t)row * 512 + col) = pk2(v0, v1);
    }
    {
        const int p = tid & 63, cq = tid >> 6;
#pragma unroll
        for (int h2 = 0; h2 < 2; ++h2) { const int c = cq + 8 * h2; const float Cr = Cc[(c * 64 + p) * 2], Ci = Cc[(c * 64 + p) * 2 + 1];
#pragma unroll 4
            for (int e = 1; e <= 16; ++e) { const float pr = pw[(p * 17 + e) * 2], pi = pw[(p * 17 + e) * 2 + 1]; const float wr = Cr * pr - Ci * pi, wi = Cr * pi + Ci * pr;
                const int t = d == 0 ? e - 1 : 16 - e; bf16_t* rowp = TM + (size_t)(t * 16 + c) * 512 + 256 + d * 128 + p;
                rowp[0] = (bf16_t)f2bf(wr); rowp[64] = (bf16_t)f2bf(-wi); } }
    }
    {
        const int sc = tid & 255, e = sc >> 4, cp = sc & 15, ph = tid >> 8, s_ = d == 0 ? 15 - e : e;
#pragma unroll 4
        for (int it = 0; it < 32; ++it) { const int p = ph + 2 * it; const float pr = pw[(p * 17 + e) * 2], pi = pw[(p * 17 + e) * 2 + 1], br = Bb[(p * 16 + cp) * 2], bi = Bb[(p * 16 + cp) * 2 + 1];
            Ms[(size_t)(d * 128 + p) * 256 + s_ * 16 + cp] = (bf16_t)f2bf(pr * br - pi * bi); Ms[(size_t)(d * 128 + 64 + p) * 256 + s_ * 16 + cp] = (bf16_t)f2bf(pr * bi + pi * br); }
    }
    __syncthreads();
}

constexpr int N_PHASES = 14;
__global__ void __launch_bounds__(NWAVES * 64, 2) mega_fwd(Args args) {
    extern __shared__ __attribute__((aligned(16))) unsigned char lds_raw[];
    LAS unsigned char* lds = (LAS unsigned char*)lds_raw;
    volatile LAS unsigned* MISC = (volatile LAS unsigned*)(lds + MISC_OFF);
    const int wave_s = __builtin_amdgcn_readfirstlane((int)threadIdx.x >> 6);
#define PHASE_LANES int lane = hw_lane(); asm volatile("" : "+v"(lane)); const int wave = wave_s; const int ptid = wave * 64 + lane; (void)ptid;
    const int G = gridDim.x; int vcu; { const int bx = blockIdx.x; vcu = (G % 8 == 0) ? (bx % 8) * (G / 8) + bx / 8 : bx; }
    unsigned char* ws = args.ws; unsigned char* dout = (unsigned char*)args.out;
    unsigned* ctl = (unsigned*)(ws + OFF_CTL);
    if (wave_s == 0) { const int l0 = hw_lane(); if (l0 < 32) MISC[l0] = 0u; }
    __syncthreads();
    XcdBarrier bar = xcd_barrier_post(ctl + CW_BAR + args.li * XCD_BAR_WORDS, MISC + 8, wave_s);
    const int lo = args.ph_lo, hi = args.ph_hi;
#ifndef REP_P0
#define REP_P0 1
#endif
#ifndef REP_INPROJ
#define REP_INPROJ 1
#endif
#ifndef REP_EG
#define REP_EG 1
#endif
#ifndef DRY_NA
#define DRY_NA 0
#endif
#ifndef DRY_DIL
#define DRY_DIL 0
#endif
#ifndef REP_SCAN
#define REP_SCAN 1
#endif
#ifndef REP_Y
#define REP_Y 1
#endif
#ifndef DRYVAR
#define DRYVAR 0
#endif
#ifndef CT_SKIP
#define CT_SKIP 0
#endif
#ifndef PHASE_MASK
#define PHASE_MASK 0x3fff
#endif
#define INR(k) (lo <= (k) && (k) < hi)
#define IN(k) (((PHASE_MASK >> (k)) & 1) && INR(k))
#define INL(j) (((PHASE_MASK >> ((j) + 1)) & 1) && INR(pb + (j)))
#define SEAM(k) do { if (INR(k) && INR((k) + 1)) xcd_barrier(bar, wave_s); } while (0)

    bf16_t* proj = (bf16_t*)(ws + OFF_PROJ); bf16_t* xag = (bf16_t*)(ws + OFF_XAG); bf16_t* xb = (bf16_t*)(ws + OFF_XB); float* Ebuf = (float*)(ws + OFF_XB);
    bf16_t* Gb = (bf16_t*)(ws + OFF_G); float* sspart = (float*)(ws + OFF_SS);
    float* rpbs = (float*)(ws + OFF_RPBS); float* t5tb = (float*)(ws + OFF_T5TB);

    if (IN(0)) for (int rep_ = 0; rep_ < REP_P0; ++rep_) {
        PHASE_LANES
        const int NTB = 128;
        for (int ti = vcu; ti < NTB; ti += G) {
            const int l = ti >> 6, g = (ti >> 1) & 31, d = ti & 1;
            bf16_t* TM = (bf16_t*)(l == 0 ? dout + DO_TM0 : ws + OFF_TM1) + (size_t)g * 256 * 512;
            bf16_t* Ms = (bf16_t*)(l == 0 ? dout + DO_MS0 : ws + OFF_MS1) + (size_t)g * 256 * 256;
            p0_ssm_tables(args, l, g, d, TM, Ms, (LAS float*)lds, wave_s);
        }
        {
            const float* rpb = args.in[14]; const float* t5 = args.in[15];
            for (int i = vcu * NWAVES * 64 + ptid; i < att::RPBS_F; i += G * NWAVES * 64) {
                const int ii = i & 63, rr = (i >> 6) % 15, h = (i / (64 * 15)) & 7, c = (i / (64 * 15 * 8)) & 3, l = i / (64 * 15 * 8 * 4); const int cr = ii + c - 17;
                rpbs[i] = (ii + c < 64 && cr >= 0 && cr <= 30) ? rpb[(((size_t)l * 8 + h) * 15 + rr) * 31 + cr] * 1.4426950408889634f : 0.f; }
            for (int i = vcu * NWAVES * 64 + ptid; i < att::T5TB_F + att::T5S_F; i += G * NWAVES * 64) {
                int h, pat, idx;
                if (i < att::T5TB_F) { idx = i % att::TBW; pat = (i / att::TBW) % 3; h = i / (3 * att::TBW); }
                else { const int i2 = i - att::T5TB_F; const int c = (i2 / att::TBW) & 3; h = i2 / (4 * att::TBW); pat = 0; idx = i2 % att::TBW - c; }
                const int w = idx - att::TBOFF; const int d = pat == 0 ? 16 : (pat == 1 ? 4 : 1);
                t5tb[i] = (idx >= 0 && w >= 0 && w <= 128) ? t5[t5_bucket_dev(d * (w - 64)) * 8 + h] * 1.4426950408889634f : att::NEG; }
        }
        {
            LAS float* scr = (LAS float*)(lds + wave * 16384);
            constexpr int I_IN = (DM / 64) * (IN_COLS / 32), I_OUT = (MIXW / 64) * (DM / 32), I_GLU = (512 / 64) * (512 / 32), I_L = I_IN + I_OUT + I_GLU, I_TOT = 2 * I_L + NTOK;
            const int NW_ALL = G * NWAVES, gw = vcu * NWAVES + wave; const bool tblk = vcu < NTB && G > NTB;
            const int NW2 = tblk ? 0 : (G - NTB) * NWAVES, gw2 = (vcu - NTB) * NWAVES + wave;
            const int P1N = G > NTB ? 9 : (I_TOT + NW_ALL - 1) / NW_ALL, I_P1 = P1N * NW_ALL < I_TOT ? P1N * NW_ALL : I_TOT;
            for (int pass = 0; pass < 2; ++pass) {
                const int i0 = pass == 0 ? gw : I_P1 + gw2, i1 = pass == 0 ? I_P1 : I_TOT, st = pass == 0 ? NW_ALL : NW2;
                if (pass == 1 && NW2 == 0) break;
                for (int it = i0; it < i1; it += st) {
                    if (it >= 2 * I_L) { const int mrow = it - 2 * I_L; p0_xrow(args.in[0] + (size_t)mrow * DM, xb + (size_t)mrow * DM, sspart + (size_t)mrow * 16, lane); continue; }
                    const int l = it / I_L; int r = it % I_L;
                    if (r < I_IN) { const int nblk = IN_COLS / 32, kb = r / nblk, nb = r % nblk;
                        p0_transpose_item(args.in[2] + (size_t)l * DM * IN_COLS, DM, IN_COLS, (bf16_t*)(l == 0 ? dout + DO_WINT0 : ws + OFF_WINT1), 64 * kb, inproj_src_col(32 * nb), 32 * nb, args.in[1] + l * DM, scr, lane); continue; }
                    r -= I_IN;
                    if (r < I_OUT) { const int nblk = DM / 32, kb = r / nblk, nb = r % nblk;
                        p0_transpose_item(args.in[3] + (size_t)l * MIXW * DM, MIXW, DM, (bf16_t*)(ws + (l == 0 ? OFF_WOUTT0 : OFF_WOUTT1)), 64 * kb, 32 * nb, 32 * nb, nullptr, scr, lane); continue; }
                    r -= I_OUT;
                    { const int nblk = 512 / 32, kb = r / nblk, nb = r % nblk;
                        p0_transpose_item(args.in[12] + (size_t)l * 512 * 512, 512, 512, (bf16_t*)(l == 0 ? dout + DO_GLUT0 : ws + OFF_GLUT1), 64 * kb, 32 * nb, 32 * nb, nullptr, scr, lane); }
                }
            }
        }
    }
    SEAM(0);

    for (int l = 0; l < DEPTH; ++l) {
        const int pb = 1 + 6 * l;
        const bf16_t* WinT = (const bf16_t*)(l == 0 ? dout + DO_WINT0 : ws + OFF_WINT1);
        const bf16_t* WoutT = (const bf16_t*)(ws + (l == 0 ? OFF_WOUTT0 : OFF_WOUTT1));
        const bf16_t* GluT = (const bf16_t*)(l == 0 ? dout + DO_GLUT0 : ws + OFF_GLUT1);
        const bf16_t* TM = (const bf16_t*)(l == 0 ? dout + DO_TM0 : ws + OFF_TM1);
        const bf16_t* Ms = (const bf16_t*)(l == 0 ? dout + DO_MS0 : ws + OFF_MS1);
        if (INL(0)) for (int rep_ = 0; rep_ < REP_INPROJ; ++rep_) {
            pg8::Gemm gm{xb, WinT, DM, DM, DM, 0, 0}; pg8::StaticOrder S; S.init(NTOK, IN_COLS, G, (int)blockIdx.x);
            pg8::EpiInProj E{sspart, proj, xag};
            pg8::gemm_phase<pg8::EpiInProj, pg8::StaticOrder>(lds, gm, S, E, wave_s);
        }
        SEAM(pb + 0);
        if (INL(1)) {
            if (!(CT_SKIP & 1) && !(args.skip & 1)) for (int rep_ = 0; rep_ < REP_EG; ++rep_) { pg8::Gemm gm{xag, Ms, 512, 256, 256, (size_t)NCHUNK_TOT * 512, (size_t)256 * 256}; pg8::BatchOrder S; S.init(4, 32, G, vcu);
              pg8::EpiE E{Ebuf};
              pg8::gemm_phase<pg8::EpiE, pg8::BatchOrder>(lds, gm, S, E, wave_s); }
            __syncthreads();
            PHASE_LANES
            LAS char* vbuf = (LAS char*)(lds + wave * att::WAVE_LDS);
            const int gw = vcu * NWAVES + wave, NGW = G * NWAVES;
            for (int rep_ = 0; rep_ < DRY_NA; ++rep_) for (int t = gw; t < 8192; t += NGW) att::na_task(proj, rpbs + (size_t)l * 4 * 8 * 15 * 64, t, vbuf, lane, Gb);
            if (!(CT_SKIP & 2) && !(args.skip & 2)) for (int bt = vcu; bt < 1024; bt += G) att::na_block_task(proj, rpbs + (size_t)l * 4 * 8 * 15 * 64, bt, (LAS char*)lds, lane, wave);
            for (int rep_ = 0; rep_ < DRY_DIL; ++rep_) for (int t = gw; t < 8192; t += NGW) att::dil_task<DRYVAR>(proj, t5tb, t, vbuf, lane, Gb);
            if (!(CT_SKIP & 4) && !(args.skip & 4)) for (int bt = vcu; bt < 512; bt += G) att::dil_block_task(proj, t5tb, bt, (LAS char*)lds, lane, wave);
        }
        SEAM(pb + 1);
        if (INL(2)) for (int rep_ = 0; rep_ < REP_SCAN; ++rep_) {
            PHASE_LANES
            const float* lam_re = args.in[4]; const float* lam_im = args.in[5]; const float* log_dt = args.in[6];
            LAS float* sx = (LAS float*)lds;
            for (int cg = vcu; cg < 256; cg += G) {
                const int g = cg >> 3, b = (cg >> 1) & 3, d = cg & 1, p = lane, pg = (l * 2 + d) * 32 + g;
                const float lre = lam_re[pg * 64 + p], lim = lam_im[pg * 64 + p], dt = expf(log_dt[pg]);
                const float er = expf(lre * dt); float ar = er * cosf(lim * dt), ai = er * sinf(lim * dt);
#pragma unroll
                for (int i = 0; i < 4; ++i) { const float t = ar * ar - ai * ai; ai = 2.f * ar * ai; ar = t; }
                const float* Ep = Ebuf + ((size_t)g * NCHUNK_TOT + b * NCHUNK) * 256 + d * 128 + p;
                bf16_t* Cp = xag + ((size_t)g * NCHUNK_TOT + b * NCHUNK) * 512 + 256 + d * 128 + p;
                float er_[32], ei_[32];
#pragma unroll
                for (int i = 0; i < 32; ++i) { const int s = wave * 32 + i, k = d == 0 ? s : NCHUNK - 1 - s; er_[i] = Ep[(size_t)k * 256]; ei_[i] = Ep[(size_t)k * 256 + 64]; }
                float cr = 0.f, ci = 0.f;
#pragma unroll
                for (int i = 0; i < 32; ++i) { const float xr = er_[i], xi = ei_[i]; er_[i] = cr; ei_[i] = ci; const float t = ar * cr - ai * ci + xr; ci = ar * ci + ai * cr + xi; cr = t; }
                sx[(wave * 64 + lane) * 2] = cr; sx[(wave * 64 + lane) * 2 + 1] = ci;
                float a32r = ar, a32i = ai;
#pragma unroll
                for (int i = 0; i < 5; ++i) { const float t = a32r * a32r - a32i * a32i; a32i = 2.f * a32r * a32i; a32r = t; }
                __syncthreads();
                float inr = 0.f, ini = 0.f;
                for (int j = 0; j < wave; ++j) { const float tr = sx[(j * 64 + lane) * 2], ti = sx[(j * 64 + lane) * 2 + 1]; const float t = a32r * inr - a32i * ini + tr; ini = a32r * ini + a32i * inr + ti; inr = t; }
                float pr = inr, pi = ini;
#pragma unroll
                for (int i = 0; i < 32; ++i) { const int s = wave * 32 + i, k = d == 0 ? s : NCHUNK - 1 - s;
                    Cp[(size_t)k * 512] = (bf16_t)f2bf(er_[i] + pr); Cp[(size_t)k * 512 + 64] = (bf16_t)f2bf(ei_[i] + pi);
                    const float t = ar * pr - ai * pi; pi = ar * pi + ai * pr; pr = t; }
                __syncthreads();
            }
        }
        SEAM(pb + 2);
        if (INL(3)) for (int rep_ = 0; rep_ < REP_Y; ++rep_) {
            pg8::Gemm gm{xag, TM, 512, 512, 512, (size_t)NCHUNK_TOT * 512, (size_t)256 * 512}; pg8::BatchOrder S; S.init(4, 32, G, vcu);
            pg8::EpiY E{Gb};
            pg8::gemm_phase<pg8::EpiY, pg8::BatchOrder>(lds, gm, S, E, wave_s);
        }
        SEAM(pb + 3);
        if (INL(4)) {
            pg8::Gemm gm{Gb, GluT, 512, 512, 512, 0, 0}; pg8::StaticOrder S; S.init(NTOK, 512, G, (int)blockIdx.x);
            pg8::EpiGlu E{Gb, args.in[13] + l * 512, proj};
            pg8::gemm_phase<pg8::EpiGlu, pg8::StaticOrder>(lds, gm, S, E, wave_s);
        }
        SEAM(pb + 4);
        if (INL(5)) {
            pg8::Gemm gm{proj, WoutT, PLD, MIXW, MIXW, 0, 0}; pg8::StaticOrder S; S.init(NTOK, DM, G, (int)blockIdx.x);
            pg8::EpiOutProj E{l == 0 ? args.in[0] : args.out, args.out, xb, sspart, l == 0 ? 1 : 0};
            pg8::gemm_phase<pg8::EpiOutProj, pg8::StaticOrder>(lds, gm, S, E, wave_s);
        }
        SEAM(pb + 5);
    }
    if (IN(13)) {
        PHASE_LANES
        const float* fg = args.in[16];
        const int gw = vcu * NWAVES + wave, NGW = G * NWAVES;
        for (int m = gw; m < NTOK; m += NGW) {
            const f32x4* sp = (const f32x4*)(sspart + (size_t)m * 16);
            const f32x4 s0 = sp[0], s1 = sp[1], s2 = sp[2], s3 = sp[3];
            const float ss = (((s0[0] + s0[1]) + (s0[2] + s0[3])) + ((s1[0] + s1[1]) + (s1[2] + s1[3]))) + (((s2[0] + s2[1]) + (s2[2] + s2[3])) + ((s3[0] + s3[1]) + (s3[2] + s3[3])));
            const float rinv = rsqrtf(ss * (1.0f / DM) + RMS_EPS);
            f32x4* xr = (f32x4*)(args.out + (size_t)m * DM) + lane;
#pragma unroll
            for (int j = 0; j < 4; ++j) { const f32x4 gv = *((const f32x4*)fg + lane + 64 * j); xr[64 * j] = xr[64 * j] * rinv * gv; }
        }
    }
#undef IN
#undef INL
#undef INR
#undef SEAM
}
#define HOST_PLAN launch_mega(d_in, d_out, d_ws, stream, 0, N_PHASES, 0, 0);
static int g_grid = 0;
static void launch_mega(void* const* d_in, void* d_out, void* d_ws, hipStream_t stream, int lo, int hi, int li, int skip) {
    Args a{};
    for (int i = 0; i < 17; ++i) a.in[i] = (const float*)d_in[i];
    a.out = (float*)d_out; a.ws = (unsigned char*)d_ws; a.ph_lo = lo; a.ph_hi = hi; a.li = li; a.skip = skip;
    hipLaunchKernelGGL(mega_fwd, dim3(g_grid), dim3(NWAVES * 64), LDS_BYTES, stream, a);
    const hipError_t le = hipPeekAtLastError();
    if (le != hipSuccess) fprintf(stderr, "kernel_launch: launch failed: %s (grid %d)\n", hipGetErrorName(le), g_grid);
}
extern "C" void kernel_launch(void* const* d_in, const int* in_sizes, int n_in, void* d_out, int out_size, void* d_ws, size_t ws_size, hipStream_t stream) {
    if (g_grid == 0) {
        if (n_in != 17 || in_sizes[0] != NTOK * DM || out_size != NTOK * DM || ws_size < WS_NEED) { fprintf(stderr, "kernel_launch: unexpected shapes (n_in %d in0 %d out %d ws %zu need %zu)\n", n_in, n_in > 0 ? in_sizes[0] : -1, out_size, ws_size, (size_t)WS_NEED); g_grid = -1; return; }
        int dev = 0, cus = 0, per_cu = 0;
        if (hipGetDevice(&dev) != hipSuccess || hipDeviceGetAttribute(&cus, hipDeviceAttributeMultiprocessorCount, dev) != hipSuccess) { g_grid = -1; return; }
        if (hipFuncSetAttribute((const void*)mega_fwd, hipFuncAttributeMaxDynamicSharedMemorySize, LDS_BYTES) != hipSuccess) { fprintf(stderr, "kernel_launch: hipFuncSetAttribute failed\n"); g_grid = -1; return; }
        if (hipOccupancyMaxActiveBlocksPerMultiprocessor(&per_cu, (const void*)mega_fwd, NWAVES * 64, LDS_BYTES) != hipSuccess || per_cu < 1) { fprintf(stderr, "kernel_launch: occupancy query says %d\n", per_cu); per_cu = 1; }
        (void)hipGetLastError();
        g_grid = cus * 1;
    }
    if (g_grid < 0) return;
    (void)hipMemsetAsync((char*)d_ws + OFF_CTL, 0, CTL_ZERO_BYTES, stream);
    HOST_PLAN
}
```

Baseline: 1.021 ms.

## Fuse SSM chain GEMM-scan-GEMM per chain and co-schedule with attention phases

Replaces the separate grid-wide phases for the chunk-state GEMM, the cross-chunk scan and the Y GEMM with a per-(group,batch) chain that a single workgroup runs end to end using a one-unit scheduler. Attention block tasks run in the same phase with a static split of work between chain-owning and other CUs, which removes several grid-wide barriers and lets attention overlap the SSM chain. The attention inner step is refactored to precompute LDS base pointers and unroll by two. It also adds dry-run and skip flags plus a DILVAR variant hook for timing experiments, which cost extra code paths and risk load imbalance between CUs.

```diff
diff --git a/kernel.hip b/kernel.hip
--- a/kernel.hip
+++ b/kernel.hip
@@ -71,6 +71,8 @@
     }
 };
 
+struct OneUnit { Unit u; __host__ __device__ bool next(int i, Unit& o) const { if (i != 0) return false; o = u; return true; } };
+
 __device__ __forceinline__ unsigned cvt_pk_bf16(float lo, float hi) { unsigned r; asm volatile("v_cvt_pk_bf16_f32 %0, %1, %2" : "=v"(r) : "v"(lo), "v"(hi)); return r; }
 __device__ __forceinline__ u32x4 pack8(const f32x4 v0, const f32x4 v1) { u32x4 w; w.x = cvt_pk_bf16(v0[0], v0[1]); w.y = cvt_pk_bf16(v0[2], v0[3]); w.z = cvt_pk_bf16(v1[0], v1[1]); w.w = cvt_pk_bf16(v1[2], v1[3]); return w; }
 __device__ __forceinline__ float bfl(unsigned w) { return __builtin_bit_cast(float, w << 16); }
@@ -147,7 +149,7 @@
 };
 struct EpiGlu {
     static constexpr bool PERM = true, AFTER_DRAIN = false;
-    const bf16_t* G; const float* bias; bf16_t* proj;
+    const bf16_t* G; const float* bias; bf16_t* proj; int dry;
     __device__ __forceinline__ static float sig(float v) { return __builtin_amdgcn_rcpf(1.0f + __builtin_amdgcn_exp2f(-1.4426950408889634f * v)); }
     __device__ __forceinline__ void operator()(const f32x4 (&acc)[2][2][4][2], const Unit& u, int wr, int wc, int fr, int fq) const {
         const int row0 = u.pm * BM + wr * 64 + fr, colt = u.pn * BM + wc * 32 + 8 * fq;
@@ -172,7 +174,7 @@
                         const float g1 = (e & 1) ? bfh(gw1) : bfl(gw1), z1 = (e & 1) ? bfh(zw1) : bfl(zw1);
                         o0[e] = g0 * sig(a0[e]) * (z0 * sig(z0)); o1[e] = g1 * sig(a1[e]) * (z1 * sig(z1));
                     }
-                    *(u32x4*)zp = pack8(o0, o1);
+                    if (!dry) *(u32x4*)zp = pack8(o0, o1); else asm volatile("" :: "v"(o0), "v"(o1));
                     asm volatile("" ::: "memory");
                 }
         }
@@ -180,7 +182,7 @@
 };
 struct EpiOutProj {
     static constexpr bool PERM = true, AFTER_DRAIN = false;
-    const float* xold; float* xout; bf16_t* xb; float* sspart; int write_xb;
+    const float* xold; float* xout; bf16_t* xb; float* sspart; int write_xb; int dry;
     __device__ __forceinline__ void operator()(const f32x4 (&acc)[2][2][4][2], const Unit& u, int wr, int wc, int fr, int fq) const {
         const int row0 = u.pm * BM + wr * 64 + fr, colt = u.pn * BM + wc * 32 + 8 * fq;
 #pragma unroll
@@ -193,12 +195,12 @@
                 for (int bj = 0; bj < 2; ++bj) {
                     const size_t off = (size_t)row * DM + colt + bj * HALF;
                     const f32x4 n0 = *(const f32x4*)(xold + off) + acc[ai][bj][m][0], n1 = *(const f32x4*)(xold + off + 4) + acc[ai][bj][m][1];
-                    *(f32x4*)(xout + off) = n0; *(f32x4*)(xout + off + 4) = n1;
-                    if (write_xb) *(u32x4*)(xb + off) = pack8(n0, n1);
+                    if (!dry) { *(f32x4*)(xout + off) = n0; *(f32x4*)(xout + off + 4) = n1;
+                    if (write_xb) *(u32x4*)(xb + off) = pack8(n0, n1); }
                     ssl += ((n0[0] * n0[0] + n0[1] * n0[1]) + (n0[2] * n0[2] + n0[3] * n0[3])) + ((n1[0] * n1[0] + n1[1] * n1[1]) + (n1[2] * n1[2] + n1[3] * n1[3]));
                 }
                 ssl += __shfl_xor(ssl, 16); ssl += __shfl_xor(ssl, 32);
-                if (fq == 0) sspart[(size_t)row * 16 + u.pn * 4 + wc] = ssl;
+                if (fq == 0 && !dry) sspart[(size_t)row * 16 + u.pn * 4 + wc] = ssl; else asm volatile("" :: "v"(ssl));
                 asm volatile("" ::: "memory");
             }
     }
@@ -503,8 +505,49 @@
 constexpr int NA_IMG = 480 * 128;
 __device__ __forceinline__ int fK(int kidx) { return (kidx >> 1) & 7; }
 __device__ __forceinline__ int fV(int kidx) { return ((kidx >> 1) & 3) * 2; }
-__device__ __forceinline__ void na_block_task(bf16_t* proj, const float* rpbs, int bt, LAS char* lds, int lane, int wave) {
-    asm volatile("" : "+v"(lane));
+constexpr int DIL_IMG = 400 * 128;
+struct QF { bf16x8 q0, q1; };
+struct LdsBases { LAS const char* ka; LAS const char* kb; LAS const char* v[4]; };
+__device__ __forceinline__ LdsBases lds_bases(LAS const char* Kimg, LAS const char* Vimg, int k0  , int v0k  , int lane) {
+    const int g = lane >> 4, pp = lane & 3, ch = pp >> 1; LdsBases b;
+    b.ka = Kimg + k0 * 128 + ((g ^ fK(k0)) * 16); b.kb = Kimg + k0 * 128 + (((4 + g) ^ fK(k0)) * 16);
+    const int f0 = fV(v0k);
+#pragma unroll
+    for (int mt = 0; mt < 4; ++mt) b.v[mt] = Vimg + v0k * 128 + (pp & 1) * 8 + (((mt * 2 + ch) ^ f0) * 16);
+    return b;
+}
+template <class MF>
+__device__ __forceinline__ void lds_step(State& st, const QF& qf, const LdsBases& B, int so, const Bias& bs, MF maskfn) {
+    const bf16x8 a00 = *(LAS const bf16x8*)(B.ka + so), a01 = *(LAS const bf16x8*)(B.kb + so);
+    const bf16x8 a10 = *(LAS const bf16x8*)(B.ka + so + 2048), a11 = *(LAS const bf16x8*)(B.kb + so + 2048);
+    f32x4 s0 = (f32x4){0.f, 0.f, 0.f, 0.f}, s1 = s0;
+    s0 = __builtin_amdgcn_mfma_f32_16x16x32_bf16(a00, qf.q0, s0, 0, 0, 0); s0 = __builtin_amdgcn_mfma_f32_16x16x32_bf16(a01, qf.q1, s0, 0, 0, 0);
+    s1 = __builtin_amdgcn_mfma_f32_16x16x32_bf16(a10, qf.q0, s1, 0, 0, 0); s1 = __builtin_amdgcn_mfma_f32_16x16x32_bf16(a11, qf.q1, s1, 0, 0, 0);
+    f32x4 t0 = s0 * C2 + bs.b0, t1 = s1 * C2 + bs.b1;
+    maskfn(t0, t1);
+    const float mloc = max2f(max3f(max3f(t0[0], t0[1], t0[2]), t0[3], t1[0]), max3f(t1[1], t1[2], t1[3]));
+    if (__builtin_amdgcn_ballot_w64(mloc > st.m + THR) != 0ull) {
+        float mx = max2f(mloc, __shfl_xor(mloc, 16)); mx = max2f(mx, __shfl_xor(mx, 32));
+        const float mn = max2f(st.m, mx); const float alpha = __builtin_amdgcn_exp2f(st.m - mn);
+        st.m = mn; st.l *= alpha;
+#pragma unroll
+        for (int mt = 0; mt < 4; ++mt) st.acc[mt] = st.acc[mt] * alpha;
+    }
+    const float mn = st.m; f32x4 p0, p1;
+#pragma unroll
+    for (int e = 0; e < 4; ++e) { p0[e] = __builtin_amdgcn_exp2f(t0[e] - mn); p1[e] = __builtin_amdgcn_exp2f(t1[e] - mn); }
+    st.l += (((p0[0] + p0[1]) + (p0[2] + p0[3])) + ((p1[0] + p1[1]) + (p1[2] + p1[3])));
+    u32x4 pw; pw.x = cvtpk(p0[0], p0[1]); pw.y = cvtpk(p0[2], p0[3]); pw.z = cvtpk(p1[0], p1[1]); pw.w = cvtpk(p1[2], p1[3]);
+    const bf16x8 pb = __builtin_bit_cast(bf16x8, pw);
+#pragma unroll
+    for (int mt = 0; mt < 4; ++mt) {
+        const s16x4 lo = vtr(B.v[mt] + so), hi = vtr(B.v[mt] + so + 2048);
+        const bf16x8 av = (bf16x8){lo[0], lo[1], lo[2], lo[3], hi[0], hi[1], hi[2], hi[3]};
+        st.acc[mt] = __builtin_amdgcn_mfma_f32_16x16x32_bf16(av, pb, st.acc[mt], 0, 0, 0);
+    }
+}
+__device__ __forceinline__ void na_block_task(bf16_t* proj, const float* rpbs, int bt, LAS char* lds, int wave, bf16_t* dry) {
+    int lane = hw_lane();
     const int jt = bt & 3, rb = (bt >> 2) & 7, h = (bt >> 5) & 7, b = bt >> 8;
     const int r0 = 8 * rb, j0 = 16 * jt;
     int w0 = j0 - 8; w0 = w0 < 0 ? 0 : (w0 > 32 ? 32 : w0);
@@ -538,84 +581,21 @@
     Bias bs; bs.b0 = *(const f32x4*)tb; bs.b1 = *(const f32x4*)(tb + 16);
     __syncthreads();
     const int kbase = (rs - Rb) * 32;
-#pragma unroll 1
+    const LdsBases Bn = lds_bases(Kimg, Vimg, kbase + q, kbase + 4 * g + qq, lane);
+    QF qf; qf.q0 = bq0; qf.q1 = bq1;
+    auto mk = [=](f32x4& t0, f32x4& t1) {
+#pragma unroll
+        for (int x = 0; x < 4; ++x) { if ((unsigned)(kc0 + x) >= 16u) t0[x] = NEG; if ((unsigned)(kc0 + 16 + x) >= 16u) t1[x] = NEG; } };
+#pragma unroll 2
     for (int ks = 0; ks < 8; ++ks) {
         Bias nb = bs; if (ks + 1 < 8) { const float* tp = tb + (ks + 1) * 64; nb.b0 = *(const f32x4*)tp; nb.b1 = *(const f32x4*)(tp + 16); }
-        const int k0 = kbase + ks * 32 + q, k1 = k0 + 16;
-        const bf16x8 a00 = *(LAS const bf16x8*)(Kimg + k0 * 128 + ((g ^ fK(k0)) * 16)), a01 = *(LAS const bf16x8*)(Kimg + k0 * 128 + (((4 + g) ^ fK(k0)) * 16));
-        const bf16x8 a10 = *(LAS const bf16x8*)(Kimg + k1 * 128 + ((g ^ fK(k1)) * 16)), a11 = *(LAS const bf16x8*)(Kimg + k1 * 128 + (((4 + g) ^ fK(k1)) * 16));
-        f32x4 s0 = (f32x4){0.f, 0.f, 0.f, 0.f}, s1 = s0;
-        s0 = __builtin_amdgcn_mfma_f32_16x16x32_bf16(a00, bq0, s0, 0, 0, 0); s0 = __builtin_amdgcn_mfma_f32_16x16x32_bf16(a01, bq1, s0, 0, 0, 0);
-        s1 = __builtin_amdgcn_mfma_f32_16x16x32_bf16(a10, bq0, s1, 0, 0, 0); s1 = __builtin_amdgcn_mfma_f32_16x16x32_bf16(a11, bq1, s1, 0, 0, 0);
-        f32x4 t0 = s0 * C2 + bs.b0, t1 = s1 * C2 + bs.b1;
-#pragma unroll
-        for (int x = 0; x < 4; ++x) { if ((unsigned)(kc0 + x) >= 16u) t0[x] = NEG; if ((unsigned)(kc0 + 16 + x) >= 16u) t1[x] = NEG; }
-        const float mloc = max2f(max3f(max3f(t0[0], t0[1], t0[2]), t0[3], t1[0]), max3f(t1[1], t1[2], t1[3]));
-        if (__builtin_amdgcn_ballot_w64(mloc > st.m + THR) != 0ull) {
-            float mx = max2f(mloc, __shfl_xor(mloc, 16)); mx = max2f(mx, __shfl_xor(mx, 32));
-            const float mn = max2f(st.m, mx); const float alpha = __builtin_amdgcn_exp2f(st.m - mn);
-            st.m = mn; st.l *= alpha;
-#pragma unroll
-            for (int mt = 0; mt < 4; ++mt) st.acc[mt] = st.acc[mt] * alpha;
-        }
-        const float mn = st.m; f32x4 p0, p1;
-#pragma unroll
-        for (int e = 0; e < 4; ++e) { p0[e] = __builtin_amdgcn_exp2f(t0[e] - mn); p1[e] = __builtin_amdgcn_exp2f(t1[e] - mn); }
-        st.l += (((p0[0] + p0[1]) + (p0[2] + p0[3])) + ((p1[0] + p1[1]) + (p1[2] + p1[3])));
-        u32x4 pw; pw.x = cvtpk(p0[0], p0[1]); pw.y = cvtpk(p0[2], p0[3]); pw.z = cvtpk(p1[0], p1[1]); pw.w = cvtpk(p1[2], p1[3]);
-        const bf16x8 pb = __builtin_bit_cast(bf16x8, pw);
-        const int v0k = kbase + ks * 32 + 4 * g + qq, v1k = v0k + 16;
-        LAS const char* vr0 = Vimg + v0k * 128 + (pp & 1) * 8; LAS const char* vr1 = Vimg + v1k * 128 + (pp & 1) * 8;
-        const int f0 = fV(v0k), f1 = fV(v1k), ch = pp >> 1;
-#pragma unroll
-        for (int mt = 0; mt < 4; ++mt) {
-            const s16x4 lo = vtr(vr0 + (((mt * 2 + ch) ^ f0) * 16)), hi = vtr(vr1 + (((mt * 2 + ch) ^ f1) * 16));
-            const bf16x8 av = (bf16x8){lo[0], lo[1], lo[2], lo[3], hi[0], hi[1], hi[2], hi[3]};
-            st.acc[mt] = __builtin_amdgcn_mfma_f32_16x16x32_bf16(av, pb, st.acc[mt], 0, 0, 0);
-        }
+        lds_step(st, qf, Bn, ks * 4096, bs, mk);
         bs = nb;
     }
-    finish(st, pb_ + tq * PLD + PC_QB + h * 64, pb_ + tq * PLD + PC_ZB + h * 64, lane);
+    finish(st, dry ? dry + (((size_t)bt * 8 + wave) * 16 + q) * 64 : pb_ + tq * PLD + PC_QB + h * 64, pb_ + tq * PLD + PC_ZB + h * 64, lane);
     __syncthreads();
 }
 
-constexpr int DIL_IMG = 400 * 128;
-struct QF { bf16x8 q0, q1; };
-__device__ __forceinline__ void lds_step(State& st, const QF& qf, LAS const char* Kimg, LAS const char* Vimg, int k0, int v0k, const Bias& bs, bool needm, int pk, int d, int lane) {
-    const int g = lane >> 4, pp = lane & 3; const int k1 = k0 + 16, v1k = v0k + 16;
-    const bf16x8 a00 = *(LAS const bf16x8*)(Kimg + k0 * 128 + ((g ^ fK(k0)) * 16)), a01 = *(LAS const bf16x8*)(Kimg + k0 * 128 + (((4 + g) ^ fK(k0)) * 16));
-    const bf16x8 a10 = *(LAS const bf16x8*)(Kimg + k1 * 128 + ((g ^ fK(k1)) * 16)), a11 = *(LAS const bf16x8*)(Kimg + k1 * 128 + (((4 + g) ^ fK(k1)) * 16));
-    f32x4 s0 = (f32x4){0.f, 0.f, 0.f, 0.f}, s1 = s0;
-    s0 = __builtin_amdgcn_mfma_f32_16x16x32_bf16(a00, qf.q0, s0, 0, 0, 0); s0 = __builtin_amdgcn_mfma_f32_16x16x32_bf16(a01, qf.q1, s0, 0, 0, 0);
-    s1 = __builtin_amdgcn_mfma_f32_16x16x32_bf16(a10, qf.q0, s1, 0, 0, 0); s1 = __builtin_amdgcn_mfma_f32_16x16x32_bf16(a11, qf.q1, s1, 0, 0, 0);
-    f32x4 t0 = s0 * C2 + bs.b0, t1 = s1 * C2 + bs.b1;
-    if (needm) {
-#pragma unroll
-        for (int x = 0; x < 4; ++x) { if ((unsigned)(pk + d * x) >= (unsigned)SEQ) t0[x] = NEG; if ((unsigned)(pk + d * (16 + x)) >= (unsigned)SEQ) t1[x] = NEG; }
-    }
-    const float mloc = max2f(max3f(max3f(t0[0], t0[1], t0[2]), t0[3], t1[0]), max3f(t1[1], t1[2], t1[3]));
-    if (__builtin_amdgcn_ballot_w64(mloc > st.m + THR) != 0ull) {
-        float mx = max2f(mloc, __shfl_xor(mloc, 16)); mx = max2f(mx, __shfl_xor(mx, 32));
-        const float mn = max2f(st.m, mx); const float alpha = __builtin_amdgcn_exp2f(st.m - mn);
-        st.m = mn; st.l *= alpha;
-#pragma unroll
-        for (int mt = 0; mt < 4; ++mt) st.acc[mt] = st.acc[mt] * alpha;
-    }
-    const float mn = st.m; f32x4 p0, p1;
-#pragma unroll
-    for (int e = 0; e < 4; ++e) { p0[e] = __builtin_amdgcn_exp2f(t0[e] - mn); p1[e] = __builtin_amdgcn_exp2f(t1[e] - mn); }
-    st.l += (((p0[0] + p0[1]) + (p0[2] + p0[3])) + ((p1[0] + p1[1]) + (p1[2] + p1[3])));
-    u32x4 pw; pw.x = cvtpk(p0[0], p0[1]); pw.y = cvtpk(p0[2], p0[3]); pw.z = cvtpk(p1[0], p1[1]); pw.w = cvtpk(p1[2], p1[3]);
-    const bf16x8 pb = __builtin_bit_cast(bf16x8, pw);
-    LAS const char* vr0 = Vimg + v0k * 128 + (pp & 1) * 8; LAS const char* vr1 = Vimg + v1k * 128 + (pp & 1) * 8;
-    const int f0 = fV(v0k), f1 = fV(v1k), ch = pp >> 1;
-#pragma unroll
-    for (int mt = 0; mt < 4; ++mt) {
-        const s16x4 lo = vtr(vr0 + (((mt * 2 + ch) ^ f0) * 16)), hi = vtr(vr1 + (((mt * 2 + ch) ^ f1) * 16));
-        const bf16x8 av = (bf16x8){lo[0], lo[1], lo[2], lo[3], hi[0], hi[1], hi[2], hi[3]};
-        st.acc[mt] = __builtin_amdgcn_mfma_f32_16x16x32_bf16(av, pb, st.acc[mt], 0, 0, 0);
-    }
-}
 template <class PF>
 __device__ __forceinline__ void stage_keys(bf16_t* pb_, int h, int kcol, int vcol, int nkeys, PF posfn, LAS char* Kimg, LAS char* Vimg, int lane, int wave) {
     const int kl = lane >> 3, c = lane & 7;
@@ -626,15 +606,16 @@
         __builtin_amdgcn_global_load_lds((const unsigned*)(row + vcol + ((c ^ fV(key)) * 8)), (LAS unsigned*)(Vimg + ii * 1024), 16, 0, 0);
     }
 }
-__device__ __forceinline__ void dil_block_task(bf16_t* proj, const float* tbl, int bt, LAS char* lds, int lane, int wave) {
-    asm volatile("" : "+v"(lane));
+template <int VAR = 0>
+__device__ __forceinline__ void dil_block_task(bf16_t* proj, const float* tbl, int bt, LAS char* lds, int wave, bf16_t* dry) {
+    int lane = hw_lane();
     const int qb = bt & 15, h = (bt >> 4) & 7, b = bt >> 7;
     const int q = lane & 15, g = lane >> 4, qq = q >> 2;
     const int q0 = qb * 256;
     const int ra = 4 * (wave >> 1) + (wave & 1), rb = ra + 2;
     bf16_t* pb_ = proj + (size_t)b * SEQ * PLD;
     LAS char* Kimg = lds; LAS char* Vimg = lds + DIL_IMG;
-    stage_keys(pb_, h, PC_KC, PC_VC, 400, [&](int k) { return q0 - 64 + k; }, Kimg, Vimg, lane, wave);
+    if (VAR != 4) stage_keys(pb_, h, PC_KC, PC_VC, 400, [&](int k) { return q0 - 64 + k; }, Kimg, Vimg, lane, wave);
     QF qa, qbf;
     { const bf16_t* qp = pb_ + (size_t)(q0 + ra + 16 * q) * PLD + PC_QC + h * 64 + g * 8; qa.q0 = *(const bf16x8*)qp; qa.q1 = *(const bf16x8*)(qp + 32);
       qp += 2 * PLD; qbf.q0 = *(const bf16x8*)qp; qbf.q1 = *(const bf16x8*)(qp + 32); }
@@ -645,75 +626,83 @@
     __syncthreads();
     {
         const bool needm = (q0 - 64 < 0) || (q0 + 15 + 383 - 64 > SEQ - 1);
-#pragma unroll 1
-        for (int ks = 0; ks < 12; ++ks) {
+        const LdsBases Ba = lds_bases(Kimg, Vimg, ra + q, ra + 4 * g + qq, lane), Bb = lds_bases(Kimg, Vimg, rb + q, rb + 4 * g + qq, lane);
+#pragma unroll 2
+        for (int ks = 0; ks < (VAR == 3 ? 0 : 12); ++ks) {
             Bias bs; bs.b0 = *(const f32x4*)(tbl + (to2 + (unsigned)(ks * 32))); bs.b1 = *(const f32x4*)(tbl + (to2 + (unsigned)(ks * 32 + 16)));
             const int u0 = ks * 32;
-            lds_step(sa, qa, Kimg, Vimg, u0 + ra + q, u0 + ra + 4 * g + qq, bs, needm, q0 + ra + u0 - 64 + 4 * g, 1, lane);
-            lds_step(sb, qbf, Kimg, Vimg, u0 + rb + q, u0 + rb + 4 * g + qq, bs, needm, q0 + rb + u0 - 64 + 4 * g, 1, lane);
+            auto mk = [&](int pk) { return [=](f32x4& t0, f32x4& t1) { if (needm) {
+#pragma unroll
+                for (int x = 0; x < 4; ++x) { if ((unsigned)(pk + x) >= (unsigned)SEQ) t0[x] = NEG; if ((unsigned)(pk + 16 + x) >= (unsigned)SEQ) t1[x] = NEG; } } }; };
+            lds_step(sa, qa, Ba, ks * 4096, bs, mk(q0 + ra + u0 - 64 + 4 * g));
+            lds_step(sb, qbf, Bb, ks * 4096, bs, mk(q0 + rb + u0 - 64 + 4 * g));
         }
     }
     __syncthreads();
     asm volatile("" : "+v"(lane));
 #pragma unroll 1
-    for (int t = 0; t < 2; ++t) {
+    for (int t = 0; t < (VAR == 2 ? 0 : 2); ++t) {
         const int q = lane & 15, g = lane >> 4, qq = q >> 2;
         const unsigned to1 = (unsigned)((h * 3 + 1) * TBW + TBOFF + 4 * g - 4 * q);
         const int c0 = 2 * t;
-        stage_keys(pb_, h, PC_KC, PC_VC, 392, [&](int k) { const int cl = k >= 196 ? 1 : 0; return q0 - 256 + c0 + cl + 4 * (k - 196 * cl); }, Kimg, Vimg, lane, wave);
+        if (VAR != 4) stage_keys(pb_, h, PC_KC, PC_VC, 392, [&](int k) { const int cl = k >= 196 ? 1 : 0; return q0 - 256 + c0 + cl + 4 * (k - 196 * cl); }, Kimg, Vimg, lane, wave);
         const int r = t == 0 ? ra : rb, cl = r & 1, kb = cl * 196 + (r >> 2);
         const bool needm = (q0 - 256 < 0) || (q0 + 15 + 4 * 127 > SEQ - 1);
+        const LdsBases Bc = lds_bases(Kimg, Vimg, kb + q, kb + 4 * g + qq, lane);
         __syncthreads();
-#pragma unroll 1
+#pragma unroll 2
         for (int ks = 0; ks < 6; ++ks) {
             Bias bs; bs.b0 = *(const f32x4*)(tbl + (to1 + (unsigned)(ks * 32))); bs.b1 = *(const f32x4*)(tbl + (to1 + (unsigned)(ks * 32 + 16)));
             const int u0 = ks * 32;
-            if (t == 0) lds_step(sa, qa, Kimg, Vimg, kb + u0 + q, kb + u0 + 4 * g + qq, bs, needm, q0 + r + 4 * (u0 - 64 + 4 * g), 4, lane);
-            else        lds_step(sb, qbf, Kimg, Vimg, kb + u0 + q, kb + u0 + 4 * g + qq, bs, needm, q0 + r + 4 * (u0 - 64 + 4 * g), 4, lane);
+            const int pk = q0 + r + 4 * (u0 - 64 + 4 * g);
+            auto mk = [=](f32x4& t0, f32x4& t1) { if (needm) {
+#pragma unroll
+                for (int x = 0; x < 4; ++x) { if ((unsigned)(pk + 4 * x) >= (unsigned)SEQ) t0[x] = NEG; if ((unsigned)(pk + 4 * (16 + x)) >= (unsigned)SEQ) t1[x] = NEG; } } };
+            if (t == 0) lds_step(sa, qa, Bc, ks * 4096, bs, mk);
+            else        lds_step(sb, qbf, Bc, ks * 4096, bs, mk);
         }
         __syncthreads();
     }
-    asm volatile("" : "+v"(lane));
-    LAS char* vbuf = lds + wave * WAVE_LDS;
-    { const int q = lane & 15, g = lane >> 4;
+    lane = hw_lane();
+    {
+    const int q = lane & 15, g = lane >> 4, qq = q >> 2;
+    LAS char* wbuf = lds + wave * 16384;
     const char* kbase = (const char*)(pb_ + PC_KC + h * 64); const char* vbase = (const char*)(pb_ + PC_VC + h * 64);
-    const unsigned klane = (unsigned)g * 16u, vlane = (unsigned)(lane & 1) * 64u; const int sv = lane >> 1;
+    const int kl = lane >> 3, c = lane & 7;
     const unsigned to0 = (unsigned)(T5TB_F + (h * 4 + (q & 3)) * TBW + TBOFF + 4 * g - (q & ~3));
+    struct RowStage { u32x4 k[4], v[4]; };
 #pragma unroll 1
-    for (int t = 0; t < 2; ++t) {
+    for (int t = 0; t < (VAR == 1 ? 0 : 2); ++t) {
         const int qr = q0 + (t == 0 ? ra : rb);
-        auto issue = [&](int ks, Stage& s, Bias& bsn) {
+        auto issue = [&](int ks, RowStage& s, Bias& bsn) {
             const int pbase = qr + 16 * (ks * 32 - 64);
-            int p0 = pbase + 16 * q, p1 = p0 + 256, pv = pbase + 16 * sv;
-            p0 = p0 < 0 ? 0 : (p0 > SEQ - 1 ? SEQ - 1 : p0); p1 = p1 < 0 ? 0 : (p1 > SEQ - 1 ? SEQ - 1 : p1); pv = pv < 0 ? 0 : (pv > SEQ - 1 ? SEQ - 1 : pv);
-            const char* ka = kbase + ((unsigned)p0 * (unsigned)(PLD * 2) + klane); const char* kb2 = kbase + ((unsigned)p1 * (unsigned)(PLD * 2) + klane);
-            const char* va = vbase + ((unsigned)pv * (unsigned)(PLD * 2) + vlane);
-            s.k00 = *(const bf16x8*)ka; s.k01 = *(const bf16x8*)(ka + 64); s.k10 = *(const bf16x8*)kb2; s.k11 = *(const bf16x8*)(kb2 + 64);
-            s.v0 = *(const u32x4*)va; s.v1 = *(const u32x4*)(va + 16); s.v2 = *(const u32x4*)(va + 32); s.v3 = *(const u32x4*)(va + 48);
+#pragma unroll
+            for (int i = 0; i < 4; ++i) { int pos = pbase + 16 * (8 * i + kl); pos = pos < 0 ? 0 : (pos > SEQ - 1 ? SEQ - 1 : pos);
+                const unsigned off = (unsigned)pos * (unsigned)(PLD * 2) + (unsigned)c * 16u;
+                s.k[i] = *(const u32x4*)(kbase + off); s.v[i] = *(const u32x4*)(vbase + off); }
             bsn.b0 = *(const f32x4*)(tbl + (to0 + (unsigned)(ks * 32))); bsn.b1 = *(const f32x4*)(tbl + (to0 + (unsigned)(ks * 32 + 16)));
         };
-        auto compute = [&](int ks, const Stage& s, const Bias& bsn, State& st, const QF& qf) {
-            LAS char* vt = vbuf + (ks & 1) * VTILE;
-            write_v(s, vt, lane);
-            f32x4 t0, t1; qk(s, bsn, qf.q0, qf.q1, t0, t1);
-            const int pbase = qr + 16 * (ks * 32 - 64);
-            if (pbase < 0 || pbase + 31 * 16 > SEQ - 1) {
-                const int pk = pbase + 64 * g;
-#pragma unroll
-                for (int x = 0; x < 4; ++x) { if ((unsigned)(pk + 16 * x) >= (unsigned)SEQ) t0[x] = NEG; if ((unsigned)(pk + 16 * (16 + x)) >= (unsigned)SEQ) t1[x] = NEG; }
-            }
-            softmax_pv(st, t0, t1, vt, lane);
+        auto compute = [&](int ks, const RowStage& s, const Bias& bsn, State& st, const QF& qf) {
+            LAS char* Kw = wbuf + (ks & 1) * 8192; LAS char* Vw = Kw + 4096;
+#pragma unroll
+            for (int i = 0; i < 4; ++i) { const int key = 8 * i + kl;
+                *(LAS u32x4*)(Kw + key * 128 + ((c ^ fK(key)) * 16)) = s.k[i]; *(LAS u32x4*)(Vw + key * 128 + ((c ^ fV(key)) * 16)) = s.v[i]; }
+            const LdsBases Bw = lds_bases(Kw, Vw, q, 4 * g + qq, lane);
+            const int pbase = qr + 16 * (ks * 32 - 64); const bool needm = pbase < 0 || pbase + 31 * 16 > SEQ - 1; const int pk = pbase + 64 * g;
+            lds_step(st, qf, Bw, 0, bsn, [=](f32x4& t0, f32x4& t1) { if (needm) {
+#pragma unroll
+                for (int x = 0; x < 4; ++x) { if ((unsigned)(pk + 16 * x) >= (unsigned)SEQ) t0[x] = NEG; if ((unsigned)(pk + 16 * (16 + x)) >= (unsigned)SEQ) t1[x] = NEG; } } });
         };
-        Stage A, B; Bias X, Y;
+        RowStage A, B; Bias X, Y;
         issue(0, A, X); issue(1, B, Y);
-        if (t == 0) { compute(0, A, X, sa, qa); issue(2, A, X); compute(1, B, Y, sa, qa); issue(3, B, Y); compute(2, A, X, sa, qa); issue(4, A, X); compute(3, B, Y, sa, qa); compute(4, A, X, sa, qa); }
-        else        { compute(0, A, X, sb, qbf); issue(2, A, X); compute(1, B, Y, sb, qbf); issue(3, B, Y); compute(2, A, X, sb, qbf); issue(4, A, X); compute(3, B, Y, sb, qbf); compute(4, A, X, sb, qbf); }
+        compute(0, A, X, sa, qa); issue(2, A, X); compute(1, B, Y, sa, qa); issue(3, B, Y); compute(2, A, X, sa, qa); issue(4, A, X); compute(3, B, Y, sa, qa); compute(4, A, X, sa, qa);
+        { const State ts = sa; sa = sb; sb = ts; const QF tq = qa; qa = qbf; qbf = tq; }
     }
     }
     asm volatile("" : "+v"(lane));
     { const int q = lane & 15;
-    finish(sa, pb_ + (size_t)(q0 + ra + 16 * q) * PLD + PC_QC + h * 64, pb_ + (size_t)(q0 + ra + 16 * q) * PLD + PC_ZC + h * 64, lane);
-    finish(sb, pb_ + (size_t)(q0 + rb + 16 * q) * PLD + PC_QC + h * 64, pb_ + (size_t)(q0 + rb + 16 * q) * PLD + PC_ZC + h * 64, lane); }
+    finish(sa, dry ? dry + (((size_t)bt * 16 + ra) * 16 + q) * 64 : pb_ + (size_t)(q0 + ra + 16 * q) * PLD + PC_QC + h * 64, pb_ + (size_t)(q0 + ra + 16 * q) * PLD + PC_ZC + h * 64, lane);
+    finish(sb, dry ? dry + (((size_t)bt * 16 + rb) * 16 + q) * 64 : pb_ + (size_t)(q0 + rb + 16 * q) * PLD + PC_QC + h * 64, pb_ + (size_t)(q0 + rb + 16 * q) * PLD + PC_ZC + h * 64, lane); }
     __syncthreads();
 }
 #undef LAS
@@ -923,7 +912,7 @@
     __syncthreads();
 }
 
-constexpr int N_PHASES = 14;
+constexpr int N_PHASES = 10;
 __global__ void __launch_bounds__(NWAVES * 64, 2) mega_fwd(Args args) {
     extern __shared__ __attribute__((aligned(16))) unsigned char lds_raw[];
     LAS unsigned char* lds = (LAS unsigned char*)lds_raw;
@@ -965,16 +954,17 @@
 #define CT_SKIP 0
 #endif
 #ifndef PHASE_MASK
-#define PHASE_MASK 0x3fff
+#define PHASE_MASK 0x3ff
 #endif
 #define INR(k) (lo <= (k) && (k) < hi)
-#define IN(k) (((PHASE_MASK >> (k)) & 1) && INR(k))
+#define IN(k) (((PHASE_MASK >> ((k) == 9 ? 5 : (k))) & 1) && INR(k))
 #define INL(j) (((PHASE_MASK >> ((j) + 1)) & 1) && INR(pb + (j)))
 #define SEAM(k) do { if (INR(k) && INR((k) + 1)) xcd_barrier(bar, wave_s); } while (0)
 
     bf16_t* proj = (bf16_t*)(ws + OFF_PROJ); bf16_t* xag = (bf16_t*)(ws + OFF_XAG); bf16_t* xb = (bf16_t*)(ws + OFF_XB); float* Ebuf = (float*)(ws + OFF_XB);
     bf16_t* Gb = (bf16_t*)(ws + OFF_G); float* sspart = (float*)(ws + OFF_SS);
     float* rpbs = (float*)(ws + OFF_RPBS); float* t5tb = (float*)(ws + OFF_T5TB);
+    const int dry = (args.skip >> 8) & 1; bf16_t* dryp = dry ? Gb : nullptr;
 
     if (IN(0)) for (int rep_ = 0; rep_ < REP_P0; ++rep_) {
         PHASE_LANES
@@ -1024,7 +1014,7 @@
     SEAM(0);
 
     for (int l = 0; l < DEPTH; ++l) {
-        const int pb = 1 + 6 * l;
+        const int pb = 1 + 4 * l;
         const bf16_t* WinT = (const bf16_t*)(l == 0 ? dout + DO_WINT0 : ws + OFF_WINT1);
         const bf16_t* WoutT = (const bf16_t*)(ws + (l == 0 ? OFF_WOUTT0 : OFF_WOUTT1));
         const bf16_t* GluT = (const bf16_t*)(l == 0 ? dout + DO_GLUT0 : ws + OFF_GLUT1);
@@ -1037,73 +1027,84 @@
         }
         SEAM(pb + 0);
         if (INL(1)) {
-            if (!(CT_SKIP & 1) && !(args.skip & 1)) for (int rep_ = 0; rep_ < REP_EG; ++rep_) { pg8::Gemm gm{xag, Ms, 512, 256, 256, (size_t)NCHUNK_TOT * 512, (size_t)256 * 256}; pg8::BatchOrder S; S.init(4, 32, G, vcu);
-              pg8::EpiE E{Ebuf};
-              pg8::gemm_phase<pg8::EpiE, pg8::BatchOrder>(lds, gm, S, E, wave_s); }
-            __syncthreads();
-            PHASE_LANES
-            LAS char* vbuf = (LAS char*)(lds + wave * att::WAVE_LDS);
-            const int gw = vcu * NWAVES + wave, NGW = G * NWAVES;
-            for (int rep_ = 0; rep_ < DRY_NA; ++rep_) for (int t = gw; t < 8192; t += NGW) att::na_task(proj, rpbs + (size_t)l * 4 * 8 * 15 * 64, t, vbuf, lane, Gb);
-            if (!(CT_SKIP & 2) && !(args.skip & 2)) for (int bt = vcu; bt < 1024; bt += G) att::na_block_task(proj, rpbs + (size_t)l * 4 * 8 * 15 * 64, bt, (LAS char*)lds, lane, wave);
-            for (int rep_ = 0; rep_ < DRY_DIL; ++rep_) for (int t = gw; t < 8192; t += NGW) att::dil_task<DRYVAR>(proj, t5tb, t, vbuf, lane, Gb);
-            if (!(CT_SKIP & 4) && !(args.skip & 4)) for (int bt = vcu; bt < 512; bt += G) att::dil_block_task(proj, t5tb, bt, (LAS char*)lds, lane, wave);
-        }
-        SEAM(pb + 1);
-        if (INL(2)) for (int rep_ = 0; rep_ < REP_SCAN; ++rep_) {
-            PHASE_LANES
-            const float* lam_re = args.in[4]; const float* lam_im = args.in[5]; const float* log_dt = args.in[6];
-            LAS float* sx = (LAS float*)lds;
-            for (int cg = vcu; cg < 256; cg += G) {
-                const int g = cg >> 3, b = (cg >> 1) & 3, d = cg & 1, p = lane, pg = (l * 2 + d) * 32 + g;
-                const float lre = lam_re[pg * 64 + p], lim = lam_im[pg * 64 + p], dt = expf(log_dt[pg]);
-                const float er = expf(lre * dt); float ar = er * cosf(lim * dt), ai = er * sinf(lim * dt);
-#pragma unroll
-                for (int i = 0; i < 4; ++i) { const float t = ar * ar - ai * ai; ai = 2.f * ar * ai; ar = t; }
-                const float* Ep = Ebuf + ((size_t)g * NCHUNK_TOT + b * NCHUNK) * 256 + d * 128 + p;
-                bf16_t* Cp = xag + ((size_t)g * NCHUNK_TOT + b * NCHUNK) * 512 + 256 + d * 128 + p;
-                float er_[32], ei_[32];
-#pragma unroll
-                for (int i = 0; i < 32; ++i) { const int s = wave * 32 + i, k = d == 0 ? s : NCHUNK - 1 - s; er_[i] = Ep[(size_t)k * 256]; ei_[i] = Ep[(size_t)k * 256 + 64]; }
-                float cr = 0.f, ci = 0.f;
-#pragma unroll
-                for (int i = 0; i < 32; ++i) { const float xr = er_[i], xi = ei_[i]; er_[i] = cr; ei_[i] = ci; const float t = ar * cr - ai * ci + xr; ci = ar * ci + ai * cr + xi; cr = t; }
-                sx[(wave * 64 + lane) * 2] = cr; sx[(wave * 64 + lane) * 2 + 1] = ci;
-                float a32r = ar, a32i = ai;
-#pragma unroll
-                for (int i = 0; i < 5; ++i) { const float t = a32r * a32r - a32i * a32i; a32i = 2.f * a32r * a32i; a32r = t; }
-                __syncthreads();
-                float inr = 0.f, ini = 0.f;
-                for (int j = 0; j < wave; ++j) { const float tr = sx[(j * 64 + lane) * 2], ti = sx[(j * 64 + lane) * 2 + 1]; const float t = a32r * inr - a32i * ini + tr; ini = a32r * ini + a32i * inr + ti; inr = t; }
-                float pr = inr, pi = ini;
-#pragma unroll
-                for (int i = 0; i < 32; ++i) { const int s = wave * 32 + i, k = d == 0 ? s : NCHUNK - 1 - s;
-                    Cp[(size_t)k * 512] = (bf16_t)f2bf(er_[i] + pr); Cp[(size_t)k * 512 + 64] = (bf16_t)f2bf(ei_[i] + pi);
-                    const float t = ar * pr - ai * pi; pi = ar * pi + ai * pr; pr = t; }
+            constexpr int NCHAIN = 128;
+            if (!(args.skip & 1)) for (int cid = vcu; cid < NCHAIN; cid += G) {
+                const int g = cid >> 2, b = cid & 3;
+                { pg8::Gemm gm{xag, Ms, 512, 256, 256, (size_t)NCHUNK_TOT * 512, (size_t)256 * 256}; pg8::OneUnit S; S.u = pg8::Unit{b, 0, g};
+                  pg8::EpiE E{Ebuf};
+                  pg8::gemm_phase<pg8::EpiE, pg8::OneUnit>(lds, gm, S, E, wave_s); }
+                asm volatile("s_waitcnt vmcnt(0)" ::: "memory"); __syncthreads();
+                {
+                    PHASE_LANES
+                    const float* lam_re = args.in[4]; const float* lam_im = args.in[5]; const float* log_dt = args.in[6];
+                    LAS float* sx = (LAS float*)lds;
+#pragma unroll 1
+                    for (int d = 0; d < 2; ++d) {
+                        const int p = lane, pg = (l * 2 + d) * 32 + g;
+                        const float lre = lam_re[pg * 64 + p], lim = lam_im[pg * 64 + p], dt = expf(log_dt[pg]);
+                        const float er = expf(lre * dt); float ar = er * cosf(lim * dt), ai = er * sinf(lim * dt);
+#pragma unroll
+                        for (int i = 0; i < 4; ++i) { const float t = ar * ar - ai * ai; ai = 2.f * ar * ai; ar = t; }
+                        const float* Ep = Ebuf + ((size_t)g * NCHUNK_TOT + b * NCHUNK) * 256 + d * 128 + p;
+                        bf16_t* Cp = xag + ((size_t)g * NCHUNK_TOT + b * NCHUNK) * 512 + 256 + d * 128 + p;
+                        float er_[32], ei_[32];
+#pragma unroll
+                        for (int i = 0; i < 32; ++i) { const int s = wave * 32 + i, k = d == 0 ? s : NCHUNK - 1 - s; er_[i] = Ep[(size_t)k * 256]; ei_[i] = Ep[(size_t)k * 256 + 64]; }
+                        float cr = 0.f, ci = 0.f;
+#pragma unroll
+                        for (int i = 0; i < 32; ++i) { const float xr = er_[i], xi = ei_[i]; er_[i] = cr; ei_[i] = ci; const float t = ar * cr - ai * ci + xr; ci = ar * ci + ai * cr + xi; cr = t; }
+                        sx[(wave * 64 + lane) * 2] = cr; sx[(wave * 64 + lane) * 2 + 1] = ci;
+                        float a32r = ar, a32i = ai;
+#pragma unroll
+                        for (int i = 0; i < 5; ++i) { const float t = a32r * a32r - a32i * a32i; a32i = 2.f * a32r * a32i; a32r = t; }
+                        __syncthreads();
+                        float inr = 0.f, ini = 0.f;
+                        for (int j = 0; j < wave; ++j) { const float tr = sx[(j * 64 + lane) * 2], ti = sx[(j * 64 + lane) * 2 + 1]; const float t = a32r * inr - a32i * ini + tr; ini = a32r * ini + a32i * inr + ti; inr = t; }
+                        float pr = inr, pi = ini;
+#pragma unroll
+                        for (int i = 0; i < 32; ++i) { const int s = wave * 32 + i, k = d == 0 ? s : NCHUNK - 1 - s;
+                            Cp[(size_t)k * 512] = (bf16_t)f2bf(er_[i] + pr); Cp[(size_t)k * 512 + 64] = (bf16_t)f2bf(ei_[i] + pi);
+                            const float t = ar * pr - ai * pi; pi = ar * pi + ai * pr; pr = t; }
+                        __syncthreads();
+                    }
+                }
+                asm volatile("s_waitcnt vmcnt(0)" ::: "memory"); __syncthreads();
+                { pg8::Gemm gm{xag, TM, 512, 512, 512, (size_t)NCHUNK_TOT * 512, (size_t)256 * 512}; pg8::OneUnit S; S.u = pg8::Unit{b, 0, g};
+                  pg8::EpiY E{Gb};
+                  pg8::gemm_phase<pg8::EpiY, pg8::OneUnit>(lds, gm, S, E, wave_s); }
                 __syncthreads();
             }
+            {
+                const float* rp = rpbs + (size_t)l * 4 * 8 * 15 * 64;
+                int nNA, naB, naS, nDI, diB, diS;
+                if (G == 2 * NCHAIN) {
+                    if (vcu < NCHAIN) { nNA = 6; naB = vcu * 6; naS = 1; nDI = 1; diB = vcu; diS = 1; }
+                    else { nNA = 2; naB = NCHAIN * 6 + (vcu - NCHAIN) * 2; naS = 1; nDI = 3; diB = NCHAIN + (vcu - NCHAIN) * 3; diS = 1; }
+                } else { nNA = (1024 - vcu + G - 1) / G; naB = vcu; naS = G; nDI = (512 - vcu + G - 1) / G; diB = vcu; diS = G; }
+#pragma unroll 1
+                for (int i = 0; i < ((args.skip & 2) ? 0 : nNA); ++i) att::na_block_task(proj, rp, naB + i * naS, (LAS char*)lds, wave_s, dryp);
+#ifdef DILVAR
+                if (dry) { for (int i = 0; i < ((args.skip & 4) ? 0 : nDI); ++i) att::dil_block_task<DILVAR>(proj, t5tb, diB + i * diS, (LAS char*)lds, wave_s, dryp); } else
+#endif
+#pragma unroll 1
+                for (int i = 0; i < ((args.skip & 4) ? 0 : nDI); ++i) att::dil_block_task(proj, t5tb, diB + i * diS, (LAS char*)lds, wave_s, dryp);
+            }
+        }
+        SEAM(pb + 1);
+        if (INL(2)) {
+            pg8::Gemm gm{Gb, GluT, 512, 512, 512, 0, 0}; pg8::StaticOrder S; S.init(NTOK, 512, G, (int)blockIdx.x);
+            pg8::EpiGlu E{Gb, args.in[13] + l * 512, proj, dry};
+            pg8::gemm_phase<pg8::EpiGlu, pg8::StaticOrder>(lds, gm, S, E, wave_s);
         }
         SEAM(pb + 2);
-        if (INL(3)) for (int rep_ = 0; rep_ < REP_Y; ++rep_) {
-            pg8::Gemm gm{xag, TM, 512, 512, 512, (size_t)NCHUNK_TOT * 512, (size_t)256 * 512}; pg8::BatchOrder S; S.init(4, 32, G, vcu);
-            pg8::EpiY E{Gb};
-            pg8::gemm_phase<pg8::EpiY, pg8::BatchOrder>(lds, gm, S, E, wave_s);
+        if (INL(3)) {
+            pg8::Gemm gm{proj, WoutT, PLD, MIXW, MIXW, 0, 0}; pg8::StaticOrder S; S.init(NTOK, DM, G, (int)blockIdx.x);
+            pg8::EpiOutProj E{l == 0 ? args.in[0] : args.out, args.out, xb, sspart, l == 0 ? 1 : 0, dry};
+            pg8::gemm_phase<pg8::EpiOutProj, pg8::StaticOrder>(lds, gm, S, E, wave_s);
         }
         SEAM(pb + 3);
-        if (INL(4)) {
-            pg8::Gemm gm{Gb, GluT, 512, 512, 512, 0, 0}; pg8::StaticOrder S; S.init(NTOK, 512, G, (int)blockIdx.x);
-            pg8::EpiGlu E{Gb, args.in[13] + l * 512, proj};
-            pg8::gemm_phase<pg8::EpiGlu, pg8::StaticOrder>(lds, gm, S, E, wave_s);
-        }
-        SEAM(pb + 4);
-        if (INL(5)) {
-            pg8::Gemm gm{proj, WoutT, PLD, MIXW, MIXW, 0, 0}; pg8::StaticOrder S; S.init(NTOK, DM, G, (int)blockIdx.x);
-            pg8::EpiOutProj E{l == 0 ? args.in[0] : args.out, args.out, xb, sspart, l == 0 ? 1 : 0};
-            pg8::gemm_phase<pg8::EpiOutProj, pg8::StaticOrder>(lds, gm, S, E, wave_s);
-        }
-        SEAM(pb + 5);
-    }
-    if (IN(13)) {
+    }
+    if (IN(9)) {
         PHASE_LANES
         const float* fg = args.in[16];
         const int gw = vcu * NWAVES + wave, NGW = G * NWAVES;
@@ -1114,7 +1115,7 @@
             const float rinv = rsqrtf(ss * (1.0f / DM) + RMS_EPS);
             f32x4* xr = (f32x4*)(args.out + (size_t)m * DM) + lane;
 #pragma unroll
-            for (int j = 0; j < 4; ++j) { const f32x4 gv = *((const f32x4*)fg + lane + 64 * j); xr[64 * j] = xr[64 * j] * rinv * gv; }
+            for (int j = 0; j < 4; ++j) { const f32x4 gv = *((const f32x4*)fg + lane + 64 * j); const f32x4 ov = xr[64 * j] * rinv * gv; if (!dry) xr[64 * j] = ov; else asm volatile("" :: "v"(ov)); }
         }
     }
 #undef IN
@@ -1122,7 +1123,10 @@
 #undef INR
 #undef SEAM
 }
-#define HOST_PLAN launch_mega(d_in, d_out, d_ws, stream, 0, N_PHASES, 0, 0);
+#ifndef EXTRA_PLAN
+#define EXTRA_PLAN
+#endif
+#define HOST_PLAN launch_mega(d_in, d_out, d_ws, stream, 0, N_PHASES, 0, 0); EXTRA_PLAN
 static int g_grid = 0;
 static void launch_mega(void* const* d_in, void* d_out, void* d_ws, hipStream_t stream, int lo, int hi, int li, int skip) {
     Args a{};
```

Measured after the change: 958.4 us. -6.1%, faster.
